# Kernel tuning notes

Hardware: AMD Instinct MI355X
Metric: run time of the kernel (lower is better)

## Reference

```python
"""One inference step of a 2-layer hybrid autoregressive decoder trunk.

Each layer applies post-norm DeepNorm residuals:
  x <- LN1(alpha*x + W_out[ mLSTM_heads(u_m) ; SSD_heads(u_s) ]),  u = x @ W_in (one combined projection)
  x <- LN2(alpha*x + ConvFFN(x))
The mixing width is split into two parallel head groups: mLSTM matrix memory (4 heads) and
Mamba-2 SSD (16 heads, 2 B/C groups). No positional encoding is used; both mixers are causal recurrences.

Inputs:
  x_prompt       (BATCH, SEQ, D_MODEL)
  x_sample       (DEC_BATCH, DEC_SEQ, D_MODEL)
  state_mlstm_C  (DEPTH, DEC_BATCH, M_HEADS, M_DK, M_DV)   stabilised matrix memory
  state_mlstm_n  (DEPTH, DEC_BATCH, M_HEADS, M_DK)         normaliser vector
  state_mlstm_m  (DEPTH, DEC_BATCH, M_HEADS)               running-max stabiliser
  state_ssm      (DEPTH, DEC_BATCH, S_HEADS, S_HEADDIM, S_STATE)
  state_ssm_conv (DEPTH, DEC_BATCH, S_CONV-1, S_CONV_DIM)  last pre-conv x/B/C rows
  state_ffn_conv (DEPTH, DEC_BATCH, FFN_CONV-1, 2*D_FF)    last up-projected rows
  weights stacked along a leading DEPTH axis.
Returns the tuple
  (y_prompt (BATCH,SEQ,D_MODEL), y_sample (DEC_BATCH,DEC_SEQ,D_MODEL),
   p_mlstm_C, p_mlstm_n, p_mlstm_m, p_ssm, p_ssm_conv, p_ffn_conv,   # leading dims (DEPTH, BATCH)
   s_mlstm_C, s_mlstm_n, s_mlstm_m, s_ssm, s_ssm_conv, s_ffn_conv)   # leading dims (DEPTH, DEC_BATCH)
each state in the layout of the corresponding state_* input.
"""
import math
import jax, jax.numpy as jnp
from jax import lax

D_MODEL = 2048
BATCH = 4
SEQ = 2048
DEPTH = 2
DEC_BATCH = 128
DEC_SEQ = 8

MIX_WIDTH = D_MODEL
M_WIDTH = MIX_WIDTH // 2
M_HEADS = 4
M_DK = M_WIDTH // M_HEADS
M_DV = M_WIDTH // M_HEADS
S_WIDTH = MIX_WIDTH - M_WIDTH
S_HEADDIM = 64
S_HEADS = S_WIDTH // S_HEADDIM
S_GROUPS = 2
S_STATE = 128
S_CONV = 4
S_CONV_DIM = S_WIDTH + 2 * S_GROUPS * S_STATE
D_FF = ((8 * D_MODEL) // 3 + 127) // 128 * 128
FFN_CONV = 3
CHUNK = 64
ALPHA = (2 * DEPTH) ** 0.25
BETA = (8 * DEPTH) ** -0.25
LN_EPS = 1e-5
GN_EPS = 1e-6
SPLIT_SIZES = (M_WIDTH, M_WIDTH, M_WIDTH, M_WIDTH, M_HEADS, M_HEADS, S_WIDTH, S_CONV_DIM, S_HEADS)
IN_DIM = M_WIDTH * 4 + M_HEADS * 2 + S_WIDTH + S_CONV_DIM + S_HEADS


def split_columns(u, sizes):
    idx = []
    acc = 0
    for s in sizes[:-1]:
        acc += s
        idx.append(acc)
    return jnp.split(u, idx, axis=-1)


def layer_norm(x, g, b):
    xf = x.astype(jnp.float32)
    mu = jnp.mean(xf, axis=-1, keepdims=True)
    var = jnp.mean(jnp.square(xf - mu), axis=-1, keepdims=True)
    return ((xf - mu) * lax.rsqrt(var + LN_EPS) * g + b).astype(x.dtype)


def causal_dwconv(xp, w, bias):
    K = w.shape[0]
    T = xp.shape[1] - K + 1
    out = xp[:, 0:T] * w[0]
    for j in range(1, K):
        out = out + xp[:, j:j + T] * w[j]
    return out + bias


def chunk_len(T):
    return CHUNK if T % CHUNK == 0 else T


def to_chunks(a, L):
    B, T = a.shape[0], a.shape[1]
    return jnp.moveaxis(a.reshape((B, T // L, L) + a.shape[2:]), 1, 0)


def from_chunks(a):
    nc, B, L = a.shape[0], a.shape[1], a.shape[2]
    return jnp.moveaxis(a, 0, 1).reshape((B, nc * L) + a.shape[3:])


def mlstm_chunk(carry, inp):
    C, n, m = carry
    q, k, v, ig, lf = inp
    L = q.shape[1]
    causal = jnp.tril(jnp.ones((L, L), dtype=bool))[None, :, :, None]
    b = jnp.cumsum(lf, axis=1)
    log_w = jnp.where(causal, b[:, :, None, :] - b[:, None, :, :] + ig[:, None, :, :], -jnp.inf)
    log_inter = b + m[:, None, :]
    m_t = jnp.maximum(log_inter, jnp.max(log_w, axis=2))
    w_intra = jnp.exp(log_w - m_t[:, :, None, :])
    w_inter = jnp.exp(log_inter - m_t)
    s = jnp.einsum('bthd,bshd->btsh', q, k) * w_intra
    num = jnp.einsum('btsh,bshe->bthe', s, v) + w_inter[..., None] * jnp.einsum('bthd,bhde->bthe', q, C)
    den = jnp.sum(s, axis=2) + w_inter * jnp.einsum('bthd,bhd->bth', q, n)
    h = num / jnp.maximum(jnp.abs(den), jnp.exp(-m_t))[..., None]
    m_end = m_t[:, -1]
    w_end = jnp.exp(b[:, -1:, :] - b + ig - m_end[:, None, :])
    decay = jnp.exp(b[:, -1] + m - m_end)
    C_new = decay[..., None, None] * C + jnp.einsum('bsh,bshd,bshe->bhde', w_end, k, v)
    n_new = decay[..., None] * n + jnp.einsum('bsh,bshd->bhd', w_end, k)
    return (C_new, n_new, m_end), h


def mlstm_mixer(q, k, v, o_pre, i_pre, f_pre, b_i, b_f, norm_w, C0, n0, m0):
    f32 = jnp.float32
    B, T = q.shape[0], q.shape[1]
    q = q.reshape(B, T, M_HEADS, M_DK).astype(f32)
    k = k.reshape(B, T, M_HEADS, M_DK).astype(f32) * (M_DK ** -0.5)
    v = v.reshape(B, T, M_HEADS, M_DV).astype(f32)
    ig = (i_pre + b_i).astype(f32)
    lf = jax.nn.log_sigmoid((f_pre + b_f).astype(f32))
    L = chunk_len(T)
    xs = (to_chunks(q, L), to_chunks(k, L), to_chunks(v, L), to_chunks(ig, L), to_chunks(lf, L))
    (C, n, m), h = lax.scan(mlstm_chunk, (C0.astype(f32), n0.astype(f32), m0.astype(f32)), xs)
    h = from_chunks(h)
    mu = jnp.mean(h, axis=-1, keepdims=True)
    var = jnp.mean(jnp.square(h - mu), axis=-1, keepdims=True)
    hn = ((h - mu) * lax.rsqrt(var + GN_EPS)).reshape(B, T, M_WIDTH) * norm_w.astype(f32)
    out = hn * jax.nn.sigmoid(o_pre.astype(f32))
    return out, C, n, m


def ssd_chunk(S, inp):
    xs, dt, a, Bm, Cm = inp
    L = xs.shape[1]
    causal = jnp.tril(jnp.ones((L, L), dtype=bool))[None, :, :, None, None]
    b = jnp.cumsum(a, axis=1)
    decay = jnp.exp(jnp.where(causal, b[:, :, None] - b[:, None], -jnp.inf))
    cb = jnp.einsum('btgn,bsgn->btsg', Cm, Bm)
    mw = cb[..., None] * decay * dt[:, None]
    y = jnp.einsum('btsgh,bsghp->btghp', mw, xs) + jnp.exp(b)[..., None] * jnp.einsum('btgn,bghpn->btghp', Cm, S)
    w_end = jnp.exp(b[:, -1:] - b) * dt
    S_new = jnp.exp(b[:, -1])[..., None, None] * S + jnp.einsum('bsgh,bsgn,bsghp->bghpn', w_end, Bm, xs)
    return S_new, y


def ssd_mixer(z, xbc, dt_pre, conv_w, conv_b, dt_bias, A_log, D_skip, norm_w, S0, conv0):
    f32 = jnp.float32
    B, T = z.shape[0], z.shape[1]
    HG = S_HEADS // S_GROUPS
    xp = jnp.concatenate([conv0.astype(xbc.dtype), xbc], axis=1)
    conv_new = xp[:, -(S_CONV - 1):]
    xbc = jax.nn.silu(causal_dwconv(xp, conv_w, conv_b)).astype(f32)
    xs, Bm, Cm = jnp.split(xbc, [S_WIDTH, S_WIDTH + S_GROUPS * S_STATE], axis=-1)
    xs = xs.reshape(B, T, S_GROUPS, HG, S_HEADDIM)
    Bm = Bm.reshape(B, T, S_GROUPS, S_STATE)
    Cm = Cm.reshape(B, T, S_GROUPS, S_STATE)
    dt = jax.nn.softplus(dt_pre.astype(f32) + dt_bias.astype(f32)).reshape(B, T, S_GROUPS, HG)
    A = -jnp.exp(A_log.astype(f32)).reshape(S_GROUPS, HG)
    a = dt * A
    L = chunk_len(T)
    S0 = S0.astype(f32).reshape(B, S_GROUPS, HG, S_HEADDIM, S_STATE)
    inp = (to_chunks(xs, L), to_chunks(dt, L), to_chunks(a, L), to_chunks(Bm, L), to_chunks(Cm, L))
    S, y = lax.scan(ssd_chunk, S0, inp)
    y = from_chunks(y) + D_skip.astype(f32).reshape(S_GROUPS, HG)[..., None] * xs
    g = (y.reshape(B, T, S_WIDTH) * jax.nn.silu(z.astype(f32))).reshape(B, T, S_GROUPS, S_WIDTH // S_GROUPS)
    g = g * lax.rsqrt(jnp.mean(jnp.square(g), axis=-1, keepdims=True) + GN_EPS)
    out = g.reshape(B, T, S_WIDTH) * norm_w.astype(f32)
    return out, S.reshape(B, S_HEADS, S_HEADDIM, S_STATE), conv_new


def conv_ffn(x, w_up, conv_w, conv_b, w_down, buf):
    up = x @ w_up
    xp = jnp.concatenate([buf.astype(up.dtype), up], axis=1)
    buf_new = xp[:, -(FFN_CONV - 1):]
    c = causal_dwconv(xp, conv_w, conv_b)
    g, val = jnp.split(c, 2, axis=-1)
    return (jax.nn.silu(g) * val) @ w_down, buf_new


def layer(x, st, p):
    C0, n0, m0, S0, sconv0, fconv0 = st
    (w_in, b_i, b_f, m_norm_w, s_conv_w, s_conv_b, dt_bias, A_log, D_skip, s_norm_w, w_out,
     ln1_g, ln1_b, w_up, f_conv_w, f_conv_b, w_down, ln2_g, ln2_b) = p
    u = x @ w_in
    q, k, v, o_pre, i_pre, f_pre, z, xbc, dt_pre = split_columns(u, SPLIT_SIZES)
    h_m, C, n, m = mlstm_mixer(q, k, v, o_pre, i_pre, f_pre, b_i, b_f, m_norm_w, C0, n0, m0)
    h_s, S, sconv = ssd_mixer(z, xbc, dt_pre, s_conv_w, s_conv_b, dt_bias, A_log, D_skip, s_norm_w, S0, sconv0)
    mix = jnp.concatenate([h_m, h_s], axis=-1).astype(x.dtype) @ w_out
    x = layer_norm(ALPHA * x + mix, ln1_g, ln1_b)
    f, fconv = conv_ffn(x, w_up, f_conv_w, f_conv_b, w_down, fconv0)
    x = layer_norm(ALPHA * x + f, ln2_g, ln2_b)
    return x, (C, n, m, S, sconv, fconv)


def trunk(x, states, params):
    new = [[] for _ in states]
    for l in range(DEPTH):
        st_l = tuple(s[l] for s in states)
        p_l = tuple(w[l] for w in params)
        x, ns = layer(x, st_l, p_l)
        for j in range(len(ns)):
            new[j].append(ns[j])
    return x, tuple(jnp.stack(a, axis=0) for a in new)


def setup_inputs(seed: int = 0) -> dict:
    key = jax.random.key(seed)
    ks = iter(jax.random.split(key, 40))
    f32 = jnp.float32

    def nrm(shape, scale):
        return scale * jax.random.normal(next(ks), shape, f32)

    x_prompt = nrm((BATCH, SEQ, D_MODEL), 1.0)
    x_sample = nrm((DEC_BATCH, DEC_SEQ, D_MODEL), 1.0)
    state_mlstm_C = nrm((DEPTH, DEC_BATCH, M_HEADS, M_DK, M_DV), 0.5)
    state_mlstm_n = nrm((DEPTH, DEC_BATCH, M_HEADS, M_DK), 0.5)
    state_mlstm_m = nrm((DEPTH, DEC_BATCH, M_HEADS), 1.0)
    state_ssm = nrm((DEPTH, DEC_BATCH, S_HEADS, S_HEADDIM, S_STATE), 0.5)
    state_ssm_conv = nrm((DEPTH, DEC_BATCH, S_CONV - 1, S_CONV_DIM), 1.0)
    state_ffn_conv = nrm((DEPTH, DEC_BATCH, FFN_CONV - 1, 2 * D_FF), 1.0)
    w_in = nrm((DEPTH, D_MODEL, IN_DIM), D_MODEL ** -0.5)
    mlstm_b_i = nrm((DEPTH, M_HEADS), 0.1)
    mlstm_b_f = jnp.linspace(3.0, 6.0, M_HEADS, dtype=f32)[None, :] + nrm((DEPTH, M_HEADS), 0.1)
    mlstm_norm_w = 1.0 + nrm((DEPTH, M_WIDTH), 0.02)
    ssm_conv_w = nrm((DEPTH, S_CONV, S_CONV_DIM), S_CONV ** -0.5)
    ssm_conv_b = nrm((DEPTH, S_CONV_DIM), 0.02)
    dt0 = jnp.exp(jax.random.uniform(next(ks), (DEPTH, S_HEADS), f32, math.log(1e-3), math.log(1e-1)))
    ssm_dt_bias = dt0 + jnp.log(-jnp.expm1(-dt0))
    ssm_A_log = jnp.log(jax.random.uniform(next(ks), (DEPTH, S_HEADS), f32, 1.0, 16.0))
    ssm_D = 1.0 + nrm((DEPTH, S_HEADS), 0.1)
    ssm_norm_w = 1.0 + nrm((DEPTH, S_WIDTH), 0.02)
    w_out = nrm((DEPTH, MIX_WIDTH, D_MODEL), BETA * MIX_WIDTH ** -0.5)
    ln1_g = 1.0 + nrm((DEPTH, D_MODEL), 0.02)
    ln1_b = nrm((DEPTH, D_MODEL), 0.02)
    ffn_w_up = nrm((DEPTH, D_MODEL, 2 * D_FF), D_MODEL ** -0.5)
    ffn_conv_w = nrm((DEPTH, FFN_CONV, 2 * D_FF), FFN_CONV ** -0.5)
    ffn_conv_b = nrm((DEPTH, 2 * D_FF), 0.02)
    ffn_w_down = nrm((DEPTH, D_FF, D_MODEL), BETA * D_FF ** -0.5)
    ln2_g = 1.0 + nrm((DEPTH, D_MODEL), 0.02)
    ln2_b = nrm((DEPTH, D_MODEL), 0.02)
    return {'x_prompt': x_prompt, 'x_sample': x_sample,
            'state_mlstm_C': state_mlstm_C, 'state_mlstm_n': state_mlstm_n, 'state_mlstm_m': state_mlstm_m,
            'state_ssm': state_ssm, 'state_ssm_conv': state_ssm_conv, 'state_ffn_conv': state_ffn_conv,
            'w_in': w_in, 'mlstm_b_i': mlstm_b_i, 'mlstm_b_f': mlstm_b_f, 'mlstm_norm_w': mlstm_norm_w,
            'ssm_conv_w': ssm_conv_w, 'ssm_conv_b': ssm_conv_b, 'ssm_dt_bias': ssm_dt_bias,
            'ssm_A_log': ssm_A_log, 'ssm_D': ssm_D, 'ssm_norm_w': ssm_norm_w, 'w_out': w_out,
            'ln1_g': ln1_g, 'ln1_b': ln1_b, 'ffn_w_up': ffn_w_up, 'ffn_conv_w': ffn_conv_w,
            'ffn_conv_b': ffn_conv_b, 'ffn_w_down': ffn_w_down, 'ln2_g': ln2_g, 'ln2_b': ln2_b}


def reference(x_prompt, x_sample, state_mlstm_C, state_mlstm_n, state_mlstm_m, state_ssm, state_ssm_conv,
              state_ffn_conv, w_in, mlstm_b_i, mlstm_b_f, mlstm_norm_w, ssm_conv_w, ssm_conv_b, ssm_dt_bias,
              ssm_A_log, ssm_D, ssm_norm_w, w_out, ln1_g, ln1_b, ffn_w_up, ffn_conv_w, ffn_conv_b,
              ffn_w_down, ln2_g, ln2_b):
    params = (w_in, mlstm_b_i, mlstm_b_f, mlstm_norm_w, ssm_conv_w, ssm_conv_b, ssm_dt_bias, ssm_A_log,
              ssm_D, ssm_norm_w, w_out, ln1_g, ln1_b, ffn_w_up, ffn_conv_w, ffn_conv_b, ffn_w_down,
              ln2_g, ln2_b)
    f32 = jnp.float32
    B = x_prompt.shape[0]
    zero_states = (jnp.zeros((DEPTH, B, M_HEADS, M_DK, M_DV), f32),
                   jnp.zeros((DEPTH, B, M_HEADS, M_DK), f32),
                   jnp.zeros((DEPTH, B, M_HEADS), f32),
                   jnp.zeros((DEPTH, B, S_HEADS, S_HEADDIM, S_STATE), f32),
                   jnp.zeros((DEPTH, B, S_CONV - 1, S_CONV_DIM), x_prompt.dtype),
                   jnp.zeros((DEPTH, B, FFN_CONV - 1, 2 * D_FF), x_prompt.dtype))
    y_prompt, (p_C, p_n, p_m, p_ssm, p_sconv, p_fconv) = trunk(x_prompt, zero_states, params)
    past = (state_mlstm_C, state_mlstm_n, state_mlstm_m, state_ssm, state_ssm_conv, state_ffn_conv)
    y_sample, (s_C, s_n, s_m, s_ssm, s_sconv, s_fconv) = trunk(x_sample, past, params)
    return (y_prompt, y_sample, p_C, p_n, p_m, p_ssm, p_sconv, p_fconv,
            s_C, s_n, s_m, s_ssm, s_sconv, s_fconv)
```

## Files before the change

kernel.hip:

```cpp
#include <hip/hip_runtime.h>
#include <hip/hip_cooperative_groups.h>
#include <cstdio>
namespace cg = cooperative_groups;

#ifndef MK_MULTI
#define MK_MULTI 0
#endif
#ifndef PROBE_REP
#define PROBE_REP -99
#endif
#ifndef PROBE_SYNCS
#define PROBE_SYNCS 0
#endif

#define DEV __device__ __forceinline__
#define LAS __attribute__((address_space(3)))
typedef unsigned short bf16_t;
typedef short bf16x8 __attribute__((ext_vector_type(8)));
typedef float f32x4 __attribute__((ext_vector_type(4)));
typedef float f32x2 __attribute__((ext_vector_type(2)));
typedef unsigned u32x4 __attribute__((ext_vector_type(4)));
typedef unsigned u32x2 __attribute__((ext_vector_type(2)));

constexpr int D = 2048, NPR = 8192, NSM = 1024, NTOK = 9216, INP = 6912, IN_DIM = 6680, DFF = 5504, DFF2 = 11008;
constexpr int UQ = 0, UK = 1024, UV = 2048, UO = 3072, UZ = 4096, UXS = 5120, UIG = 6656, UFG = 6660, UDT = 6664;
constexpr int NTHR = 512;
constexpr int LDS_BYTES = 136 * 1024;
constexpr float ALPHA = 1.41421356237309515f;

constexpr size_t O_YP = 0;
constexpr size_t O_YS = O_YP + (size_t)4 * 2048 * 2048;
constexpr size_t O_PC = O_YS + (size_t)128 * 8 * 2048;
constexpr size_t O_PN = O_PC + (size_t)2 * 4 * 4 * 256 * 256;
constexpr size_t O_PM = O_PN + (size_t)2 * 4 * 4 * 256;
constexpr size_t O_PS = O_PM + (size_t)2 * 4 * 4;
constexpr size_t O_PSC = O_PS + (size_t)2 * 4 * 16 * 64 * 128;
constexpr size_t O_PFC = O_PSC + (size_t)2 * 4 * 3 * 1536;
constexpr size_t O_SC = O_PFC + (size_t)2 * 4 * 2 * DFF2;
constexpr size_t O_SN = O_SC + (size_t)2 * 128 * 4 * 256 * 256;
constexpr size_t O_SM = O_SN + (size_t)2 * 128 * 4 * 256;
constexpr size_t O_SS = O_SM + (size_t)2 * 128 * 4;
constexpr size_t O_SSC = O_SS + (size_t)2 * 128 * 16 * 64 * 128;
constexpr size_t O_SFC = O_SSC + (size_t)2 * 128 * 3 * 1536;

constexpr size_t WS_WIN = 0;
constexpr size_t WS_WOUT = WS_WIN + (size_t)2 * INP * D * 2;
constexpr size_t WS_WUP = WS_WOUT + (size_t)2 * D * D * 2;
constexpr size_t WS_WDN = WS_WUP + (size_t)2 * DFF2 * D * 2;
constexpr size_t WS_XB = WS_WDN + (size_t)2 * D * DFF * 2;
constexpr size_t WS_XF = WS_XB + (size_t)NTOK * D * 2;
constexpr size_t WS_U = WS_XF + (size_t)NTOK * D * 4;
constexpr size_t WS_MIXIN = WS_U + (size_t)NTOK * INP * 2;
constexpr size_t WS_MIXF = WS_MIXIN + (size_t)NTOK * D * 2;
constexpr size_t WS_UP = WS_MIXF + (size_t)NTOK * D * 4;
constexpr size_t WS_ACT = WS_UP + (size_t)NTOK * DFF2 * 2;
constexpr size_t WS_PART = WS_ACT + (size_t)NTOK * DFF * 2;
constexpr size_t WS_SMALL = WS_PART + (size_t)8 * NSM * D * 4;
constexpr size_t WS_DBUF = WS_UP;
constexpr size_t WS_SBUF = WS_UP + (size_t)512 * 65536 * 4;
constexpr size_t WS_CT = WS_ACT;
constexpr size_t WS_ST = WS_ACT + (size_t)512 * 65536 * 2;
static_assert(WS_SBUF + (size_t)2048 * 8192 * 4 <= WS_ACT, "alias");
static_assert(WS_ST + (size_t)2048 * 8192 * 2 <= WS_PART, "alias");
constexpr size_t WS_NLOC = WS_SMALL;
constexpr size_t WS_NST = WS_NLOC + (size_t)512 * 256 * 4;
constexpr size_t WS_GSTAT = WS_NST + (size_t)512 * 256 * 4;
constexpr size_t WS_MST = WS_GSTAT + 4096;
constexpr size_t WS_SBSUM = WS_MST + 4096;
constexpr size_t WS_BAR = WS_SBSUM + 8192;
constexpr size_t WS_END = WS_BAR + 16384;

struct P {
    const float* x_prompt; const float* x_sample; const float* st_C; const float* st_n; const float* st_m; const float* st_ssm; const float* st_sconv; const float* st_fconv;
    const float* w_in; const float* b_i; const float* b_f; const float* m_norm_w; const float* s_conv_w; const float* s_conv_b; const float* dt_bias; const float* A_log; const float* D_skip;
    const float* s_norm_w; const float* w_out; const float* ln1_g; const float* ln1_b; const float* w_up; const float* f_conv_w; const float* f_conv_b; const float* w_down; const float* ln2_g; const float* ln2_b;
    float* out; unsigned char* ws; int ph_lo, ph_hi;
};

DEV float bf2f(bf16_t v) { return __uint_as_float(((unsigned)v) << 16); }
DEV bf16_t f2bf(float f) { unsigned u = __float_as_uint(f); u += 0x7FFFu + ((u >> 16) & 1u); return (bf16_t)(u >> 16); }
DEV unsigned pk2(float lo, float hi) { return (unsigned)f2bf(lo) | ((unsigned)f2bf(hi) << 16); }
DEV float bflo(unsigned w) { return __uint_as_float(w << 16); }
DEV float bfhi(unsigned w) { return __uint_as_float(w & 0xffff0000u); }
DEV float sigmoidf_(float x) { return __builtin_amdgcn_rcpf(1.0f + __expf(-x)); }
DEV float siluf_(float x) { return x * sigmoidf_(x); }
DEV float softplusf_(float x) { return fmaxf(x, 0.f) + log1pf(expf(-fabsf(x))); }
DEV float logsigf_(float x) { return fminf(x, 0.f) - log1pf(expf(-fabsf(x))); }
DEV float wave_sum(float v) {
#pragma unroll
    for (int o = 32; o >= 1; o >>= 1) v += __shfl_xor(v, o);
    return v; }
DEV float wave_max(float v) {
#pragma unroll
    for (int o = 32; o >= 1; o >>= 1) v = fmaxf(v, __shfl_xor(v, o));
    return v; }
DEV float wave_incl_sum(float v, int lane) {
#pragma unroll
    for (int o = 1; o < 64; o <<= 1) { float t = __shfl_up(v, o); if (lane >= o) v += t; }
    return v; }
DEV float wave_incl_max(float v, int lane) {
#pragma unroll
    for (int o = 1; o < 64; o <<= 1) { float t = __shfl_up(v, o); if (lane >= o) v = fmaxf(v, t); }
    return v; }
DEV f32x4 mfma16(bf16x8 a, bf16x8 b, f32x4 c) { return __builtin_amdgcn_mfma_f32_16x16x32_bf16(a, b, c, 0, 0, 0); }
DEV void unpack8(uint4 x, float (&f)[8]) { f[0] = bflo(x.x); f[1] = bfhi(x.x); f[2] = bflo(x.y); f[3] = bfhi(x.y); f[4] = bflo(x.z); f[5] = bfhi(x.z); f[6] = bflo(x.w); f[7] = bfhi(x.w); }

namespace pg8 {
constexpr int BM = 256, BK = 64, HALF = 128, HTB = HALF * BK * 2, STAGE_BYTES = 8 * HTB, NXCD = 8, WGM = 8;
DEV int lds_byte(int r, int c) { const int st = (r >> 4) * 2 + (c >> 5), rr = r & 15, cc = c & 31, ob = rr * 64 + cc * 2; return st * 1024 + (ob ^ (((ob >> 9) & 1) << 5)); }
DEV void stage_rc(int b, int& R, int& C) { const int st = b / 1024, sb = b % 1024, swz = sb ^ (((sb >> 9) & 1) << 5); R = (st >> 1) * 16 + swz / 64; C = (st & 1) * 32 + (swz % 64) / 2; }
DEV int perm32(int rho) { const int n = rho >> 4, i = rho & 15; return 8 * (i >> 2) + 4 * n + (i & 3); }
struct Unit { int pm, pn, k0, nt, ks; };
struct Gemm { const bf16_t* A; const bf16_t* Bt; int M, N, K; };
struct StaticOrder {
    int nM, nN, nwg, G, c, ntk;
    DEV void init(int M, int N, int K, int G_, int c_) { nM = M / BM; nN = N / BM; nwg = nM * nN; G = G_; c = c_; ntk = K / BK; }
    DEV bool next(int i, Unit& u) const {
        const long L = (long)i * G + c; if (L >= nwg) return false;
        int wgid = (int)L; { const int q = nwg / NXCD, r = nwg % NXCD, xcd = wgid % NXCD, off = wgid / NXCD; wgid = (xcd < r ? xcd * (q + 1) : r * (q + 1) + (xcd - r) * q) + off; }
        const int nig = WGM * nN, gid = wgid / nig, fm = gid * WGM, gsz = (nM - fm) < WGM ? (nM - fm) : WGM;
        u.pm = fm + ((wgid % nig) % gsz); u.pn = (wgid % nig) / gsz; u.k0 = 0; u.nt = ntk; u.ks = -1; return true;
    }
};
struct TailSplitOrder {
    StaticOrder so; int c, ntk;
    DEV void init(int K, int c_) { so.init(NPR, D, K, 256, c_); c = c_; ntk = K / BK; }
    DEV bool next(int i, Unit& u) const {
        if (i == 0) return so.next(0, u);
        if (i > 1) return false;
        const int tt = c >> 3, ks = c & 7; u.pm = 32 + (tt >> 3); u.pn = tt & 7; u.ks = ks;
        const int pairs = ntk >> 1, base = pairs >> 3, rem = pairs & 7;
        const int p0 = ks * base + (ks < rem ? ks : rem), np = base + (ks < rem ? 1 : 0);
        u.k0 = p0 * 128; u.nt = np * 2; return true;
    }
};
DEV unsigned cvt_pk_bf16(float lo, float hi) { unsigned r; asm volatile("v_cvt_pk_bf16_f32 %0, %1, %2" : "=v"(r) : "v"(lo), "v"(hi)); return r; }
struct EpiF32 {
    static constexpr bool PERM = false;
    float* C; int ldc; float* part;
    DEV void operator()(const f32x4 (&acc)[2][2][4][2], const Unit& u, int wr, int wc, int fr, int fq) const {
        const int row0 = u.pm * BM + wr * 64 + fr, col0 = u.pn * BM + wc * 32 + 4 * fq;
        float* Cb = u.ks < 0 ? C : part + (size_t)u.ks * NSM * D - (size_t)NPR * ldc;
#pragma unroll
        for (int ai = 0; ai < 2; ++ai)
#pragma unroll
            for (int m = 0; m < 4; ++m) { float* rowp = Cb + (size_t)(row0 + ai * HALF + m * 16) * ldc + col0;
#pragma unroll
                for (int bj = 0; bj < 2; ++bj)
#pragma unroll
                    for (int n = 0; n < 2; ++n) *(f32x4*)(rowp + bj * HALF + n * 16) = acc[ai][bj][m][n]; }
    }
};
struct EpiBf16 {
    static constexpr bool PERM = true;
    bf16_t* O; int ldc;
    DEV void operator()(const f32x4 (&acc)[2][2][4][2], const Unit& u, int wr, int wc, int fr, int fq) const {
        const int row0 = u.pm * BM + wr * 64 + fr; const int col0 = u.pn * BM + wc * 32 + 8 * fq;
#pragma unroll
        for (int ai = 0; ai < 2; ++ai)
#pragma unroll
            for (int m = 0; m < 4; ++m) { bf16_t* rowp = O + (size_t)(row0 + ai * HALF + m * 16) * ldc + col0;
#pragma unroll
                for (int bj = 0; bj < 2; ++bj) { const f32x4 v0 = acc[ai][bj][m][0], v1 = acc[ai][bj][m][1];
                    u32x4 w; w.x = cvt_pk_bf16(v0[0], v0[1]); w.y = cvt_pk_bf16(v0[2], v0[3]); w.z = cvt_pk_bf16(v1[0], v1[1]); w.w = cvt_pk_bf16(v1[2], v1[3]);
                    *(u32x4*)(rowp + bj * HALF) = w; } }
    }
};

template <class Epi, class Sched>
DEV void gemm_phase(LAS unsigned char* lds, const Gemm g, const Sched& S, const Epi& E) {
    int tid_ = threadIdx.x; asm volatile("" : "+v"(tid_)); const int tid = tid_, wid = __builtin_amdgcn_readfirstlane(tid >> 6), lane = tid & 63, wr = wid >> 2, wc = wid & 3, fr = lane & 15, fq = lane >> 4;
    const int K = g.K;
    unsigned voffA[2], voffB[2];
#pragma unroll
    for (int i = 0; i < 2; ++i) { int R, C; stage_rc(tid * 16 + i * 8192, R, C); const int Rb = Epi::PERM ? ((R & ~31) + perm32(R & 31)) : R;
        voffA[i] = (unsigned)(R * K + C) * 2u; voffB[i] = (unsigned)(Rb * K + C) * 2u; }
    const size_t kstep = (size_t)(BK * 2);
    const size_t hstep = (size_t)HALF * K * 2;
    const size_t tstep = 2 * hstep;
    const unsigned ldsw = (unsigned)wid * 1024u;
    const int aoff = lds_byte(wr * 64 + fr, fq * 8), boff = lds_byte(wc * 32 + fr, fq * 8);
#define PG8_SA(b, h) (((b) * 2 + (h)) * HTB)
#define PG8_SB(b, h) ((4 + (b) * 2 + (h)) * HTB)
#define PG8_STAGE(bufoff, gbase, voff) do { _Pragma("unroll") for (int _i = 0; _i < 2; ++_i) \
        __builtin_amdgcn_global_load_lds((const unsigned*)((const char*)(gbase) + (voff)[_i]), (LAS unsigned*)(lds + (bufoff) + ldsw + _i * 8192), 16, 0, 0); } while (0)
#define PG8_LDA(dst, b, h) do { _Pragma("unroll") for (int m = 0; m < 4; ++m) _Pragma("unroll") for (int k = 0; k < 2; ++k) dst[m][k] = *(const LAS bf16x8*)(lds + PG8_SA(b, h) + aoff + m * 2048 + k * 1024); } while (0)
#define PG8_LDB(dst, b, h) do { _Pragma("unroll") for (int n = 0; n < 2; ++n) _Pragma("unroll") for (int k = 0; k < 2; ++k) dst[n][k] = *(const LAS bf16x8*)(lds + PG8_SB(b, h) + boff + n * 2048 + k * 1024); } while (0)
#define PG8_MMA(ai, bj, At, Bt) do { __builtin_amdgcn_s_setprio(1); _Pragma("unroll") for (int m = 0; m < 4; ++m) _Pragma("unroll") for (int n = 0; n < 2; ++n) _Pragma("unroll") for (int k = 0; k < 2; ++k) \
        acc[ai][bj][m][n] = __builtin_amdgcn_mfma_f32_16x16x32_bf16(Bt[n][k], At[m][k], acc[ai][bj][m][n], 0, 0, 0); __builtin_amdgcn_s_setprio(0); } while (0)
#define PG8_WAIT_V(n) asm volatile("s_waitcnt vmcnt(" #n ")" ::: "memory")
#define PG8_WAIT_L(n) asm volatile("s_waitcnt lgkmcnt(" #n ")" ::: "memory")
#define PG8_BAR __builtin_amdgcn_s_barrier()
#define PG8_SCHED __builtin_amdgcn_sched_barrier(0)
    Unit cur, nxt; int ui = 0;
    if (!S.next(0, cur)) return;
    f32x4 acc[2][2][4][2];
#pragma unroll
    for (int a = 0; a < 2; ++a)
#pragma unroll
        for (int b = 0; b < 2; ++b)
#pragma unroll
            for (int m = 0; m < 4; ++m)
#pragma unroll
                for (int n = 0; n < 2; ++n) acc[a][b][m][n] = (f32x4){0.f, 0.f, 0.f, 0.f};
    bf16x8 At[4][2], B0[2][2], B1[2][2];
    const char* cA = (const char*)g.A + (size_t)cur.pm * tstep + (size_t)cur.k0 * 2; const char* cB = (const char*)g.Bt + (size_t)cur.pn * tstep + (size_t)cur.k0 * 2;
    PG8_STAGE(PG8_SB(0, 0), cB, voffB); PG8_STAGE(PG8_SA(0, 0), cA, voffA); PG8_STAGE(PG8_SB(0, 1), cB + hstep, voffB); PG8_STAGE(PG8_SA(0, 1), cA + hstep, voffA);
    if (wr == 1) PG8_BAR;
    PG8_WAIT_V(4); PG8_BAR;
    PG8_STAGE(PG8_SB(1, 0), cB + kstep, voffB); PG8_STAGE(PG8_SA(1, 0), cA + kstep, voffA); PG8_STAGE(PG8_SB(1, 1), cB + hstep + kstep, voffB);
    PG8_WAIT_V(6); PG8_BAR;
    for (;;) {
        const bool has_next = S.next(ui + 1, nxt);
        const char* nA = has_next ? (const char*)g.A + (size_t)nxt.pm * tstep + (size_t)nxt.k0 * 2 : cA; const char* nB = has_next ? (const char*)g.Bt + (size_t)nxt.pn * tstep + (size_t)nxt.k0 * 2 : cB;
        const int nt = cur.nt;
        for (int t = 0; t < nt; t += 2) {
            const bool last = (t == nt - 2);
            const char* a1 = cA + (size_t)(t + 1) * kstep;
            const char* a2 = last ? nA : cA + (size_t)(t + 2) * kstep; const char* b2 = last ? nB : cB + (size_t)(t + 2) * kstep;
            const char* a3 = a2 + kstep; const char* b3 = b2 + kstep;
            PG8_LDB(B0, 0, 0); PG8_SCHED; PG8_LDA(At, 0, 0); PG8_STAGE(PG8_SA(1, 1), a1 + hstep, voffA);
            PG8_WAIT_L(8); PG8_BAR; PG8_WAIT_L(0); PG8_MMA(0, 0, At, B0); PG8_BAR; PG8_SCHED;
            PG8_LDB(B1, 0, 1); PG8_STAGE(PG8_SB(0, 0), b2, voffB);
            PG8_BAR; PG8_WAIT_L(0); PG8_MMA(0, 1, At, B1); PG8_BAR;
            PG8_LDA(At, 0, 1); PG8_STAGE(PG8_SA(0, 0), a2, voffA);
            PG8_BAR; PG8_WAIT_L(0); PG8_MMA(1, 0, At, B0); PG8_BAR; PG8_SCHED;
            PG8_STAGE(PG8_SB(0, 1), b2 + hstep, voffB);
            PG8_WAIT_V(6); PG8_BAR; PG8_MMA(1, 1, At, B1); PG8_BAR;
            PG8_LDB(B0, 1, 0); PG8_SCHED; PG8_LDA(At, 1, 0); PG8_STAGE(PG8_SA(0, 1), a2 + hstep, voffA);
            PG8_WAIT_L(8); PG8_BAR; PG8_WAIT_L(0); PG8_MMA(0, 0, At, B0); PG8_BAR; PG8_SCHED;
            PG8_LDB(B1, 1, 1); PG8_STAGE(PG8_SB(1, 0), b3, voffB);
            PG8_BAR; PG8_WAIT_L(0); PG8_MMA(0, 1, At, B1); PG8_BAR;
            PG8_LDA(At, 1, 1); PG8_STAGE(PG8_SA(1, 0), a3, voffA);
            PG8_BAR; PG8_WAIT_L(0); PG8_MMA(1, 0, At, B0); PG8_BAR; PG8_SCHED;
            PG8_STAGE(PG8_SB(1, 1), b3 + hstep, voffB);
            PG8_WAIT_V(6); PG8_BAR; PG8_MMA(1, 1, At, B1); PG8_BAR;
        }
        E(acc, cur, wr, wc, fr, fq);
        if (!has_next) break;
#pragma unroll
        for (int a = 0; a < 2; ++a)
#pragma unroll
            for (int b = 0; b < 2; ++b)
#pragma unroll
                for (int m = 0; m < 4; ++m)
#pragma unroll
                    for (int n = 0; n < 2; ++n) acc[a][b][m][n] = (f32x4){0.f, 0.f, 0.f, 0.f};
        cur = nxt; cA = nA; cB = nB; ++ui;
    }
    PG8_WAIT_V(0);
    if (wr == 0) PG8_BAR;
    PG8_BAR;
#undef PG8_SA
#undef PG8_SB
#undef PG8_STAGE
#undef PG8_LDA
#undef PG8_LDB
#undef PG8_MMA
#undef PG8_WAIT_V
#undef PG8_WAIT_L
#undef PG8_BAR
#undef PG8_SCHED
}
}

DEV int win_srccol(int n) { return n < 4096 ? n : (n < 6656 ? n + 8 : (n < 6664 ? n - 2560 : (n < 6680 ? n : -1))); }
DEV void transpose_tile(const float* __restrict__ src, int srcN, bf16_t* __restrict__ dst, int K, int n0, int k0, int mode, float* tile) {
    const int tid = threadIdx.x;
#pragma unroll
    for (int i = 0; i < 2; ++i) {
        const int kk = (tid >> 4) + 32 * i, nn4 = (tid & 15) * 4, n = n0 + nn4;
        const int sc = mode ? win_srccol(n) : n;
        f32x4 v = (f32x4){0.f, 0.f, 0.f, 0.f};
        if (sc >= 0) v = *(const f32x4*)(src + (size_t)(k0 + kk) * srcN + sc);
        if (mode && n >= 1024 && n < 2048) v = v * 0.0625f;
        tile[kk * 65 + nn4 + 0] = v[0]; tile[kk * 65 + nn4 + 1] = v[1]; tile[kk * 65 + nn4 + 2] = v[2]; tile[kk * 65 + nn4 + 3] = v[3];
    }
    __syncthreads();
    {
        const int nn = tid >> 3, kk8 = (tid & 7) * 8;
        u32x4 w;
        w.x = pk2(tile[(kk8 + 0) * 65 + nn], tile[(kk8 + 1) * 65 + nn]); w.y = pk2(tile[(kk8 + 2) * 65 + nn], tile[(kk8 + 3) * 65 + nn]);
        w.z = pk2(tile[(kk8 + 4) * 65 + nn], tile[(kk8 + 5) * 65 + nn]); w.w = pk2(tile[(kk8 + 6) * 65 + nn], tile[(kk8 + 7) * 65 + nn]);
        *(u32x4*)(dst + (size_t)(n0 + nn) * K + k0 + kk8) = w;
    }
    __syncthreads();
}
DEV void phase_prologue(const P& p, unsigned char* lds) {
    float* tile = (float*)lds;
    constexpr int T_WIN = (INP / 64) * (D / 64), T_WOUT = (D / 64) * (D / 64), T_WUP = (DFF2 / 64) * (D / 64), T_WDN = (D / 64) * (DFF / 64);
    constexpr int T_L = T_WIN + T_WOUT + T_WUP + T_WDN, T_X = NTOK * D / 4096;
    const int total = 2 * T_L + T_X;
    for (int u = blockIdx.x; u < total; u += gridDim.x) {
        if (u < 2 * T_L) {
            const int l = u / T_L; int r = u % T_L;
            if (r < T_WIN) { const int nt = r / (D / 64), kt = r % (D / 64);
                transpose_tile(p.w_in + (size_t)l * D * IN_DIM, IN_DIM, (bf16_t*)(p.ws + WS_WIN) + (size_t)l * INP * D, D, nt * 64, kt * 64, 1, tile); }
            else if ((r -= T_WIN) < T_WOUT) { const int nt = r / (D / 64), kt = r % (D / 64);
                transpose_tile(p.w_out + (size_t)l * D * D, D, (bf16_t*)(p.ws + WS_WOUT) + (size_t)l * D * D, D, nt * 64, kt * 64, 0, tile); }
            else if ((r -= T_WOUT) < T_WUP) { const int nt = r / (D / 64), kt = r % (D / 64);
                transpose_tile(p.w_up + (size_t)l * D * DFF2, DFF2, (bf16_t*)(p.ws + WS_WUP) + (size_t)l * DFF2 * D, D, nt * 64, kt * 64, 0, tile); }
            else { r -= T_WUP; const int nt = r / (DFF / 64), kt = r % (DFF / 64);
                transpose_tile(p.w_down + (size_t)l * DFF * D, D, (bf16_t*)(p.ws + WS_WDN) + (size_t)l * D * DFF, DFF, nt * 64, kt * 64, 0, tile); }
        } else {
            const size_t e = (size_t)(u - 2 * T_L) * 4096 + threadIdx.x * 8;
            const float* s = e < (size_t)NPR * D ? p.x_prompt + e : p.x_sample + (e - (size_t)NPR * D);
            const f32x4 a = *(const f32x4*)s, b = *(const f32x4*)(s + 4);
            u32x4 w; w.x = pk2(a[0], a[1]); w.y = pk2(a[2], a[3]); w.z = pk2(b[0], b[1]); w.w = pk2(b[2], b[3]);
            *(u32x4*)((bf16_t*)(p.ws + WS_XB) + e) = w;
        }
    }
}

DEV void mlstm_local(const P& p, int l, int unit, unsigned char* lds) {
    const int bh = unit >> 5, c = unit & 31, b = bh >> 2, h = bh & 3;
    int tid_ = threadIdx.x; asm volatile("" : "+v"(tid_)); const int tid = tid_, lane = tid & 63, w = tid >> 6, fr = lane & 15, fq = lane >> 4;
    const bf16_t* U = (const bf16_t*)(p.ws + WS_U) + (size_t)(b * 2048 + c * 64) * INP;
    float* wsh = (float*)lds;
    bf16_t* KWt = (bf16_t*)(lds + 1024);
    bf16_t* Vt = KWt + 256 * 72;
    float* gstat = (float*)(p.ws + WS_GSTAT);
    if (w == 0) {
        const float ig = bf2f(U[(size_t)lane * INP + UIG + h]) + p.b_i[l * 4 + h];
        const float lf = logsigf_(bf2f(U[(size_t)lane * INP + UFG + h]) + p.b_f[l * 4 + h]);
        const float bs = wave_incl_sum(lf, lane);
        const float a = ig - bs;
        const float amax = wave_max(a);
        const float bsum = __shfl(bs, 63);
        wsh[lane] = expf(a - amax);
        if (lane == 0) { gstat[(bh * 32 + c) * 2] = bsum; gstat[(bh * 32 + c) * 2 + 1] = bsum + amax; }
    }
    __syncthreads();
#pragma unroll
    for (int i = 0; i < 4; ++i) {
        const int it = tid + 512 * i, s = it >> 5, d8 = (it & 31) * 8;
        const uint4 kv = *(const uint4*)(U + (size_t)s * INP + UK + h * 256 + d8);
        const uint4 vv = *(const uint4*)(U + (size_t)s * INP + UV + h * 256 + d8);
        const float ws_ = wsh[s];
        float kf[8]; unpack8(kv, kf);
        const unsigned vw[4] = {vv.x, vv.y, vv.z, vv.w};
#pragma unroll
        for (int j = 0; j < 8; ++j) {
            KWt[(d8 + j) * 72 + s] = f2bf(kf[j] * ws_);
            Vt[(d8 + j) * 72 + s] = (bf16_t)((j & 1) ? (vw[j >> 1] >> 16) : (vw[j >> 1] & 0xffffu));
        }
    }
    __syncthreads();
    if (tid < 256) { float a = 0.f; for (int s = 0; s < 64; ++s) a += bf2f(KWt[tid * 72 + s]); ((float*)(p.ws + WS_NLOC))[(size_t)(bh * 32 + c) * 256 + tid] = a; }
    f32x4 acc[2][16];
#pragma unroll
    for (int m = 0; m < 2; ++m)
#pragma unroll
        for (int n = 0; n < 16; ++n) acc[m][n] = (f32x4){0.f, 0.f, 0.f, 0.f};
#pragma unroll
    for (int k0 = 0; k0 < 64; k0 += 32) {
        bf16x8 a[2];
#pragma unroll
        for (int m = 0; m < 2; ++m) a[m] = *(const bf16x8*)(Vt + (32 * w + 16 * m + fr) * 72 + k0 + fq * 8);
#pragma unroll
        for (int n = 0; n < 16; ++n) {
            const bf16x8 bb = *(const bf16x8*)(KWt + (16 * n + fr) * 72 + k0 + fq * 8);
#pragma unroll
            for (int m = 0; m < 2; ++m) acc[m][n] = mfma16(a[m], bb, acc[m][n]);
        }
    }
    float* Dp = (float*)(p.ws + WS_DBUF) + (size_t)(bh * 32 + c) * 65536;
#pragma unroll
    for (int m = 0; m < 2; ++m)
#pragma unroll
        for (int n = 0; n < 16; ++n)
#pragma unroll
            for (int j = 0; j < 4; ++j) Dp[(32 * w + 16 * m + fq * 4 + j) * 256 + 16 * n + fr] = acc[m][n][j];
    __syncthreads();
}

DEV void mlstm_scan(const P& p, int l, int unit, unsigned char* lds) {
    int tid_ = threadIdx.x; asm volatile("" : "+v"(tid_)); const int bh = unit >> 4, slab = unit & 15, tid = tid_;
    float* fA = (float*)lds; float* fB = fA + 32;
    const float* gstat = (const float*)(p.ws + WS_GSTAT);
    if (tid == 0) {
        float m = 0.f;
        for (int c = 0; c < 32; ++c) {
            const float bsum = gstat[(bh * 32 + c) * 2], mloc = gstat[(bh * 32 + c) * 2 + 1];
            const float mn = fmaxf(bsum + m, mloc);
            fA[c] = expf(bsum + m - mn); fB[c] = expf(mloc - mn); m = mn;
            if (slab == 0) ((float*)(p.ws + WS_MST))[bh * 32 + c] = mn;
        }
        if (slab == 0) p.out[O_PM + l * 16 + bh] = m;
    }
    __syncthreads();
    const size_t e0 = (size_t)slab * 4096 + tid * 8;
    float run[8];
#pragma unroll
    for (int i = 0; i < 8; ++i) run[i] = 0.f;
    const float* Dp = (const float*)(p.ws + WS_DBUF) + (size_t)bh * 32 * 65536 + e0;
    bf16_t* Cp = (bf16_t*)(p.ws + WS_CT) + (size_t)bh * 32 * 65536 + e0;
    for (int c = 0; c < 32; ++c) {
        const f32x4 x0 = *(const f32x4*)(Dp + (size_t)c * 65536), x1 = *(const f32x4*)(Dp + (size_t)c * 65536 + 4);
        const float a = fA[c], bq = fB[c];
#pragma unroll
        for (int i = 0; i < 4; ++i) { run[i] = a * run[i] + bq * x0[i]; run[4 + i] = a * run[4 + i] + bq * x1[i]; }
        u32x4 wv; wv.x = pk2(run[0], run[1]); wv.y = pk2(run[2], run[3]); wv.z = pk2(run[4], run[5]); wv.w = pk2(run[6], run[7]);
        *(u32x4*)(Cp + (size_t)c * 65536) = wv;
    }
    {
        float* o = p.out + O_PC + (size_t)(l * 16 + bh) * 65536;
        const int e = (int)(e0 >> 8), d0 = (int)(e0 & 255);
#pragma unroll
        for (int i = 0; i < 8; ++i) o[(d0 + i) * 256 + e] = run[i];
    }
    if (slab == 0 && tid < 256) {
        float r = 0.f;
        const float* nl = (const float*)(p.ws + WS_NLOC) + (size_t)bh * 32 * 256 + tid;
        float* ns = (float*)(p.ws + WS_NST) + (size_t)bh * 32 * 256 + tid;
        for (int c = 0; c < 32; ++c) { r = fA[c] * r + fB[c] * nl[c * 256]; ns[c * 256] = r; }
        p.out[O_PN + (size_t)(l * 16 + bh) * 256 + tid] = r;
    }
    __syncthreads();
}

DEV void ssd_scan(const P& p, int l, int unit, unsigned char* lds) {
    int tid_ = threadIdx.x; asm volatile("" : "+v"(tid_)); const int bhd = unit >> 1, slab = unit & 1, tid = tid_;
    float* dec = (float*)lds;
    if (tid < 32) dec[tid] = expf(((const float*)(p.ws + WS_SBSUM))[bhd * 32 + tid]);
    __syncthreads();
    const size_t e0 = (size_t)slab * 4096 + tid * 8;
    float run[8];
#pragma unroll
    for (int i = 0; i < 8; ++i) run[i] = 0.f;
    const float* Sp = (const float*)(p.ws + WS_SBUF) + (size_t)bhd * 32 * 8192 + e0;
    bf16_t* Tp = (bf16_t*)(p.ws + WS_ST) + (size_t)bhd * 32 * 8192 + e0;
    for (int c = 0; c < 32; ++c) {
        const f32x4 x0 = *(const f32x4*)(Sp + (size_t)c * 8192), x1 = *(const f32x4*)(Sp + (size_t)c * 8192 + 4);
        const float a = dec[c];
#pragma unroll
        for (int i = 0; i < 4; ++i) { run[i] = a * run[i] + x0[i]; run[4 + i] = a * run[4 + i] + x1[i]; }
        u32x4 wv; wv.x = pk2(run[0], run[1]); wv.y = pk2(run[2], run[3]); wv.z = pk2(run[4], run[5]); wv.w = pk2(run[6], run[7]);
        *(u32x4*)(Tp + (size_t)c * 8192) = wv;
    }
    float* o = p.out + O_PS + (size_t)(l * 64 + bhd) * 8192 + e0;
    *(f32x4*)o = (f32x4){run[0], run[1], run[2], run[3]}; *(f32x4*)(o + 4) = (f32x4){run[4], run[5], run[6], run[7]};
    __syncthreads();
}

DEV void convstate_copy(const P& p, int l, int unit) {
    const bf16_t* Ub = (const bf16_t*)(p.ws + WS_U);
    for (int i = threadIdx.x; i < 3 * 1536; i += NTHR) {
        const int j = i / 1536, ch = i % 1536;
        if (unit < 4) p.out[O_PSC + ((size_t)(l * 4 + unit) * 3 + j) * 1536 + ch] = bf2f(Ub[(size_t)(unit * 2048 + 2045 + j) * INP + UXS + ch]);
        else { const int b = unit - 4; p.out[O_SSC + ((size_t)(l * 128 + b) * 3 + j) * 1536 + ch] = bf2f(Ub[(size_t)(NPR + b * 8 + 5 + j) * INP + UXS + ch]); }
    }
}

DEV void mlstm_out(const P& p, int l, int unit, unsigned char* lds) {
    const int bh = unit >> 5, c = unit & 31, b = bh >> 2, h = bh & 3;
    int tid_ = threadIdx.x; asm volatile("" : "+v"(tid_)); const int tid = tid_, lane = tid & 63, w = tid >> 6, fr = lane & 15, fq = lane >> 4;
    const int r0 = b * 2048 + c * 64;
    const bf16_t* U = (const bf16_t*)(p.ws + WS_U) + (size_t)r0 * INP;
    bf16_t* Qs = (bf16_t*)lds;
    bf16_t* Ks = Qs + 64 * 264;
    bf16_t* Vt = Ks + 64 * 264;
    bf16_t* Ss = Vt + 256 * 72;
    float* fl = (float*)(lds + 113664);
    float* bsh = fl; float* ash = fl + 64; float* mth = fl + 128; float* wint = fl + 192; float* rdn = fl + 256; float* qn = fl + 320; float* nprev = fl + 384; float* red = fl + 640;
    float* stat = fl + 1152;
    if (w == 0) {
        const float ig = bf2f(U[(size_t)lane * INP + UIG + h]) + p.b_i[l * 4 + h];
        const float lf = logsigf_(bf2f(U[(size_t)lane * INP + UFG + h]) + p.b_f[l * 4 + h]);
        const float bs = wave_incl_sum(lf, lane);
        const float a = ig - bs;
        const float cm = wave_incl_max(a, lane);
        const float mprev = c > 0 ? ((const float*)(p.ws + WS_MST))[bh * 32 + c - 1] : 0.f;
        const float mt = bs + fmaxf(mprev, cm);
        bsh[lane] = bs; ash[lane] = a; mth[lane] = mt; wint[lane] = expf(bs + mprev - mt);
    }
    if (tid >= 256) { const int d = tid - 256; nprev[d] = c > 0 ? ((const float*)(p.ws + WS_NST))[(size_t)(bh * 32 + c - 1) * 256 + d] : 0.f; }
#pragma unroll
    for (int i = 0; i < 4; ++i) {
        const int it = tid + 512 * i, s = it >> 5, d8 = (it & 31) * 8;
        *(uint4*)(Qs + s * 264 + d8) = *(const uint4*)(U + (size_t)s * INP + UQ + h * 256 + d8);
        *(uint4*)(Ks + s * 264 + d8) = *(const uint4*)(U + (size_t)s * INP + UK + h * 256 + d8);
        const uint4 vv = *(const uint4*)(U + (size_t)s * INP + UV + h * 256 + d8);
        const unsigned vw[4] = {vv.x, vv.y, vv.z, vv.w};
#pragma unroll
        for (int j = 0; j < 8; ++j) Vt[(d8 + j) * 72 + s] = (bf16_t)((j & 1) ? (vw[j >> 1] >> 16) : (vw[j >> 1] & 0xffffu));
    }
    __syncthreads();
    {
        const int mt_ = w >> 1, nt0 = (w & 1) * 2;
        f32x4 sacc[2] = {(f32x4){0.f, 0.f, 0.f, 0.f}, (f32x4){0.f, 0.f, 0.f, 0.f}};
#pragma unroll
        for (int k0 = 0; k0 < 256; k0 += 32) {
            const bf16x8 a = *(const bf16x8*)(Qs + (16 * mt_ + fr) * 264 + k0 + fq * 8);
#pragma unroll
            for (int n = 0; n < 2; ++n) { const bf16x8 bb = *(const bf16x8*)(Ks + (16 * (nt0 + n) + fr) * 264 + k0 + fq * 8); sacc[n] = mfma16(a, bb, sacc[n]); }
        }
#pragma unroll
        for (int n = 0; n < 2; ++n)
#pragma unroll
            for (int j = 0; j < 4; ++j) {
                const int t = 16 * mt_ + fq * 4 + j, s = 16 * (nt0 + n) + fr;
                const float val = (s <= t) ? sacc[n][j] * expf(bsh[t] - mth[t] + ash[s]) : 0.f;
                Ss[t * 72 + s] = f2bf(val);
            }
        const int t = tid >> 3, part = tid & 7;
        float a = 0.f;
        for (int d = part * 32; d < part * 32 + 32; ++d) a += bf2f(Qs[t * 264 + d]) * nprev[d];
        a += __shfl_xor(a, 1); a += __shfl_xor(a, 2); a += __shfl_xor(a, 4);
        if (part == 0) qn[t] = a;
    }
    __syncthreads();
    if (tid < 64) {
        float di = 0.f;
        for (int s = 0; s < 64; ++s) di += bf2f(Ss[tid * 72 + s]);
        const float den = di + wint[tid] * qn[tid];
        rdn[tid] = 1.0f / fmaxf(fabsf(den), expf(-mth[tid]));
    }
    const int e0 = 32 * w;
    f32x4 acc1[4][2], acc2[4][2];
#pragma unroll
    for (int m = 0; m < 4; ++m)
#pragma unroll
        for (int n = 0; n < 2; ++n) { acc1[m][n] = (f32x4){0.f, 0.f, 0.f, 0.f}; acc2[m][n] = (f32x4){0.f, 0.f, 0.f, 0.f}; }
#pragma unroll
    for (int k0 = 0; k0 < 64; k0 += 32) {
        bf16x8 a[4];
#pragma unroll
        for (int m = 0; m < 4; ++m) a[m] = *(const bf16x8*)(Ss + (16 * m + fr) * 72 + k0 + fq * 8);
#pragma unroll
        for (int n = 0; n < 2; ++n) { const bf16x8 bb = *(const bf16x8*)(Vt + (e0 + 16 * n + fr) * 72 + k0 + fq * 8);
#pragma unroll
            for (int m = 0; m < 4; ++m) acc1[m][n] = mfma16(a[m], bb, acc1[m][n]); }
    }
    if (c > 0) {
        const bf16_t* CTp = (const bf16_t*)(p.ws + WS_CT) + (size_t)(bh * 32 + c - 1) * 65536;
#pragma unroll 2
        for (int k0 = 0; k0 < 256; k0 += 32) {
            bf16x8 a[4];
#pragma unroll
            for (int m = 0; m < 4; ++m) a[m] = *(const bf16x8*)(Qs + (16 * m + fr) * 264 + k0 + fq * 8);
#pragma unroll
            for (int n = 0; n < 2; ++n) { const bf16x8 bb = *(const bf16x8*)(CTp + (size_t)(e0 + 16 * n + fr) * 256 + k0 + fq * 8);
#pragma unroll
                for (int m = 0; m < 4; ++m) acc2[m][n] = mfma16(a[m], bb, acc2[m][n]); }
        }
    }
    __syncthreads();
#pragma unroll
    for (int m = 0; m < 4; ++m)
#pragma unroll
        for (int j = 0; j < 4; ++j) {
            const int t = 16 * m + fq * 4 + j;
            const float wi = wint[t], rd = rdn[t];
            float s = 0.f;
#pragma unroll
            for (int n = 0; n < 2; ++n) { const float hv = (acc1[m][n][j] + wi * acc2[m][n][j]) * rd; acc1[m][n][j] = hv; s += hv; }
            s += __shfl_xor(s, 1); s += __shfl_xor(s, 2); s += __shfl_xor(s, 4); s += __shfl_xor(s, 8);
            if (fr == 0) red[t * 8 + w] = s;
        }
    __syncthreads();
    if (tid < 64) { float s = 0.f;
#pragma unroll
        for (int i = 0; i < 8; ++i) s += red[tid * 8 + i];
        stat[tid] = s * (1.0f / 256.0f); }
    __syncthreads();
#pragma unroll
    for (int m = 0; m < 4; ++m)
#pragma unroll
        for (int j = 0; j < 4; ++j) {
            const int t = 16 * m + fq * 4 + j;
            const float mu = stat[t];
            float s = 0.f;
#pragma unroll
            for (int n = 0; n < 2; ++n) { const float dv = acc1[m][n][j] - mu; acc1[m][n][j] = dv; s += dv * dv; }
            s += __shfl_xor(s, 1); s += __shfl_xor(s, 2); s += __shfl_xor(s, 4); s += __shfl_xor(s, 8);
            if (fr == 0) red[t * 8 + w] = s;
        }
    __syncthreads();
    if (tid < 64) { float s = 0.f;
#pragma unroll
        for (int i = 0; i < 8; ++i) s += red[tid * 8 + i];
        stat[64 + tid] = rsqrtf(s * (1.0f / 256.0f) + 1e-6f); }
    __syncthreads();
    bf16_t* MX = (bf16_t*)(p.ws + WS_MIXIN);
#pragma unroll
    for (int m = 0; m < 4; ++m)
#pragma unroll
        for (int j = 0; j < 4; ++j) {
            const int t = 16 * m + fq * 4 + j;
            const float rs = stat[64 + t];
#pragma unroll
            for (int n = 0; n < 2; ++n) {
                const int e = e0 + 16 * n + fr;
                const float o = bf2f(U[(size_t)t * INP + UO + h * 256 + e]);
                MX[(size_t)(r0 + t) * D + h * 256 + e] = f2bf(acc1[m][n][j] * rs * p.m_norm_w[l * 1024 + h * 256 + e] * sigmoidf_(o));
            }
        }
    __syncthreads();
}

DEV void ssd_conv8(const bf16_t* Urow, int tpos, const float* cw, const float* cb, int ch8, float (&o)[8]) {
    const f32x4 b0 = *(const f32x4*)(cb + ch8), b1 = *(const f32x4*)(cb + ch8 + 4);
    o[0] = b0[0]; o[1] = b0[1]; o[2] = b0[2]; o[3] = b0[3]; o[4] = b1[0]; o[5] = b1[1]; o[6] = b1[2]; o[7] = b1[3];
#pragma unroll
    for (int j = 0; j < 4; ++j) {
        const int back = 3 - j;
        if (tpos - back >= 0) {
            const uint4 x = *(const uint4*)(Urow - (size_t)back * INP + UXS + ch8);
            float xf[8]; unpack8(x, xf);
            const f32x4 w0 = *(const f32x4*)(cw + j * 1536 + ch8), w1 = *(const f32x4*)(cw + j * 1536 + ch8 + 4);
            o[0] += w0[0] * xf[0]; o[1] += w0[1] * xf[1]; o[2] += w0[2] * xf[2]; o[3] += w0[3] * xf[3];
            o[4] += w1[0] * xf[4]; o[5] += w1[1] * xf[5]; o[6] += w1[2] * xf[6]; o[7] += w1[3] * xf[7];
        }
    }
#pragma unroll
    for (int i = 0; i < 8; ++i) o[i] = siluf_(o[i]);
}

DEV void ssd_local(const P& p, int l, int unit, unsigned char* lds) {
    const int b = unit >> 6, g = (unit >> 5) & 1, c = unit & 31;
    int tid_ = threadIdx.x; asm volatile("" : "+v"(tid_)); const int tid = tid_, lane = tid & 63, w = tid >> 6, fr = lane & 15, fq = lane >> 4;
    const int r0 = b * 2048 + c * 64;
    const bf16_t* U = (const bf16_t*)(p.ws + WS_U) + (size_t)r0 * INP;
    bf16_t* XWt = (bf16_t*)lds;
    bf16_t* BmT = XWt + 512 * 72;
    float* wsh = (float*)(lds + 92160);
    {
        const int head = g * 8 + w;
        const float dt = softplusf_(bf2f(U[(size_t)lane * INP + UDT + head]) + p.dt_bias[l * 16 + head]);
        const float a = -expf(p.A_log[l * 16 + head]) * dt;
        const float bs = wave_incl_sum(a, lane);
        const float bL = __shfl(bs, 63);
        wsh[w * 64 + lane] = expf(bL - bs) * dt;
        if (lane == 0) ((float*)(p.ws + WS_SBSUM))[(b * 16 + head) * 32 + c] = bL;
    }
    __syncthreads();
    const float* cw = p.s_conv_w + (size_t)l * 4 * 1536; const float* cb = p.s_conv_b + (size_t)l * 1536;
    for (int i = 0; i < 10; ++i) {
        const int it = tid + 512 * i, tlo = it & 7, gsub = (it >> 3) & 7, blk = it >> 6, tb = blk & 7, gb = blk >> 3;
        const int t = tb * 8 + tlo, gidx = gb * 8 + gsub;
        const int ch8 = gidx < 64 ? g * 512 + gidx * 8 : 1024 + g * 128 + (gidx - 64) * 8;
        float v[8];
        ssd_conv8(U + (size_t)t * INP, c * 64 + t, cw, cb, ch8, v);
        if (gidx < 64) { const float sc = wsh[(gidx >> 3) * 64 + t];
#pragma unroll
            for (int k = 0; k < 8; ++k) XWt[(gidx * 8 + k) * 72 + t] = f2bf(v[k] * sc); }
        else {
#pragma unroll
            for (int k = 0; k < 8; ++k) BmT[((gidx - 64) * 8 + k) * 72 + t] = f2bf(v[k]); }
    }
    __syncthreads();
    f32x4 acc[4][8];
#pragma unroll
    for (int m = 0; m < 4; ++m)
#pragma unroll
        for (int n = 0; n < 8; ++n) acc[m][n] = (f32x4){0.f, 0.f, 0.f, 0.f};
#pragma unroll
    for (int k0 = 0; k0 < 64; k0 += 32) {
        bf16x8 a[4];
#pragma unroll
        for (int m = 0; m < 4; ++m) a[m] = *(const bf16x8*)(XWt + (64 * w + 16 * m + fr) * 72 + k0 + fq * 8);
#pragma unroll
        for (int n = 0; n < 8; ++n) { const bf16x8 bb = *(const bf16x8*)(BmT + (16 * n + fr) * 72 + k0 + fq * 8);
#pragma unroll
            for (int m = 0; m < 4; ++m) acc[m][n] = mfma16(a[m], bb, acc[m][n]); }
    }
    float* Sp = (float*)(p.ws + WS_SBUF) + (size_t)((b * 16 + g * 8 + w) * 32 + c) * 8192;
#pragma unroll
    for (int m = 0; m < 4; ++m)
#pragma unroll
        for (int n = 0; n < 8; ++n)
#pragma unroll
            for (int j = 0; j < 4; ++j) Sp[(16 * m + fq * 4 + j) * 128 + 16 * n + fr] = acc[m][n][j];
    __syncthreads();
}

DEV void ssd_out(const P& p, int l, int unit, unsigned char* lds) {
    const int b = unit >> 6, g = (unit >> 5) & 1, c = unit & 31;
    int tid_ = threadIdx.x; asm volatile("" : "+v"(tid_)); const int tid = tid_, lane = tid & 63, w = tid >> 6, fr = lane & 15, fq = lane >> 4;
    const int r0 = b * 2048 + c * 64;
    const bf16_t* U = (const bf16_t*)(p.ws + WS_U) + (size_t)r0 * INP;
    bf16_t* XsT = (bf16_t*)lds;
    bf16_t* Bm = XsT + 512 * 72;
    bf16_t* Cm = Bm + 64 * 136;
    float* CB = (float*)(lds + 108544);
    float* bsh = (float*)(lds + 125952);
    float* dtsh = bsh + 512;
    float* red = dtsh + 512;
    float* stat = red + 512;
    const int head = g * 8 + w;
    {
        const float dt = softplusf_(bf2f(U[(size_t)lane * INP + UDT + head]) + p.dt_bias[l * 16 + head]);
        const float a = -expf(p.A_log[l * 16 + head]) * dt;
        const float bs = wave_incl_sum(a, lane);
        bsh[w * 64 + lane] = bs; dtsh[w * 64 + lane] = dt;
    }
    const float* cw = p.s_conv_w + (size_t)l * 4 * 1536; const float* cb = p.s_conv_b + (size_t)l * 1536;
    for (int i = 0; i < 12; ++i) {
        const int it = tid + 512 * i, tlo = it & 7, gsub = (it >> 3) & 7, blk = it >> 6, tb = blk & 7, gb = blk >> 3;
        const int t = tb * 8 + tlo, gidx = gb * 8 + gsub;
        const int ch8 = gidx < 64 ? g * 512 + gidx * 8 : (gidx < 80 ? 1024 + g * 128 + (gidx - 64) * 8 : 1280 + g * 128 + (gidx - 80) * 8);
        float v[8];
        ssd_conv8(U + (size_t)t * INP, c * 64 + t, cw, cb, ch8, v);
        if (gidx < 64) {
#pragma unroll
            for (int k = 0; k < 8; ++k) XsT[(gidx * 8 + k) * 72 + t] = f2bf(v[k]); }
        else {
            u32x4 wv; wv.x = pk2(v[0], v[1]); wv.y = pk2(v[2], v[3]); wv.z = pk2(v[4], v[5]); wv.w = pk2(v[6], v[7]);
            if (gidx < 80) *(u32x4*)(Bm + t * 136 + (gidx - 64) * 8) = wv; else *(u32x4*)(Cm + t * 136 + (gidx - 80) * 8) = wv; }
    }
    __syncthreads();
    {
        const int mt_ = w >> 1, nt0 = (w & 1) * 2;
        f32x4 cacc[2] = {(f32x4){0.f, 0.f, 0.f, 0.f}, (f32x4){0.f, 0.f, 0.f, 0.f}};
#pragma unroll
        for (int k0 = 0; k0 < 128; k0 += 32) {
            const bf16x8 a = *(const bf16x8*)(Cm + (16 * mt_ + fr) * 136 + k0 + fq * 8);
#pragma unroll
            for (int n = 0; n < 2; ++n) { const bf16x8 bb = *(const bf16x8*)(Bm + (16 * (nt0 + n) + fr) * 136 + k0 + fq * 8); cacc[n] = mfma16(a, bb, cacc[n]); }
        }
#pragma unroll
        for (int n = 0; n < 2; ++n)
#pragma unroll
            for (int j = 0; j < 4; ++j) CB[(16 * mt_ + fq * 4 + j) * 68 + 16 * (nt0 + n) + fr] = cacc[n][j];
    }
    __syncthreads();
    f32x4 acc1[4][4], acc2[4][4];
#pragma unroll
    for (int m = 0; m < 4; ++m)
#pragma unroll
        for (int n = 0; n < 4; ++n) { acc1[m][n] = (f32x4){0.f, 0.f, 0.f, 0.f}; acc2[m][n] = (f32x4){0.f, 0.f, 0.f, 0.f}; }
#pragma unroll
    for (int m = 0; m < 4; ++m)
#pragma unroll
        for (int ks = 0; ks < 2; ++ks) {
            if (ks * 32 > 16 * m + 15) continue;
            const int t = 16 * m + fr, s0 = 32 * ks + fq * 8;
            const float bt = bsh[w * 64 + t];
            const f32x4 c0 = *(const f32x4*)(CB + t * 68 + s0), c1 = *(const f32x4*)(CB + t * 68 + s0 + 4);
            float mv[8];
#pragma unroll
            for (int i = 0; i < 8; ++i) { const int s = s0 + i; const float cv = i < 4 ? c0[i & 3] : c1[i & 3];
                mv[i] = (s <= t) ? cv * expf(bt - bsh[w * 64 + s]) * dtsh[w * 64 + s] : 0.f; }
            union { u32x4 u; bf16x8 v; } af;
            af.u.x = pk2(mv[0], mv[1]); af.u.y = pk2(mv[2], mv[3]); af.u.z = pk2(mv[4], mv[5]); af.u.w = pk2(mv[6], mv[7]);
#pragma unroll
            for (int n = 0; n < 4; ++n) { const bf16x8 bb = *(const bf16x8*)(XsT + (64 * w + 16 * n + fr) * 72 + 32 * ks + fq * 8); acc1[m][n] = mfma16(af.v, bb, acc1[m][n]); }
        }
    if (c > 0) {
        const bf16_t* STp = (const bf16_t*)(p.ws + WS_ST) + (size_t)((b * 16 + head) * 32 + c - 1) * 8192;
#pragma unroll
        for (int k0 = 0; k0 < 128; k0 += 32) {
            bf16x8 a[4];
#pragma unroll
            for (int m = 0; m < 4; ++m) a[m] = *(const bf16x8*)(Cm + (16 * m + fr) * 136 + k0 + fq * 8);
#pragma unroll
            for (int n = 0; n < 4; ++n) { const bf16x8 bb = *(const bf16x8*)(STp + (16 * n + fr) * 128 + k0 + fq * 8);
#pragma unroll
                for (int m = 0; m < 4; ++m) acc2[m][n] = mfma16(a[m], bb, acc2[m][n]); }
        }
    }
    const float dsk = p.D_skip[l * 16 + head];
#pragma unroll
    for (int m = 0; m < 4; ++m)
#pragma unroll
        for (int j = 0; j < 4; ++j) {
            const int t = 16 * m + fq * 4 + j;
            const float eb = expf(bsh[w * 64 + t]);
            float s = 0.f;
#pragma unroll
            for (int n = 0; n < 4; ++n) {
                const int pp = 16 * n + fr;
                const float y = acc1[m][n][j] + eb * acc2[m][n][j] + dsk * bf2f(XsT[(64 * w + pp) * 72 + t]);
                const float z = bf2f(U[(size_t)t * INP + UZ + g * 512 + w * 64 + pp]);
                const float gt = y * siluf_(z);
                acc1[m][n][j] = gt; s += gt * gt;
            }
            s += __shfl_xor(s, 1); s += __shfl_xor(s, 2); s += __shfl_xor(s, 4); s += __shfl_xor(s, 8);
            if (fr == 0) red[t * 8 + w] = s;
        }
    __syncthreads();
    if (tid < 64) { float s = 0.f;
#pragma unroll
        for (int i = 0; i < 8; ++i) s += red[tid * 8 + i];
        stat[tid] = rsqrtf(s * (1.0f / 512.0f) + 1e-6f); }
    __syncthreads();
    bf16_t* MX = (bf16_t*)(p.ws + WS_MIXIN);
#pragma unroll
    for (int m = 0; m < 4; ++m)
#pragma unroll
        for (int j = 0; j < 4; ++j) {
            const int t = 16 * m + fq * 4 + j;
            const float rs = stat[t];
#pragma unroll
            for (int n = 0; n < 4; ++n) {
                const int ch = g * 512 + w * 64 + 16 * n + fr;
                MX[(size_t)(r0 + t) * D + 1024 + ch] = f2bf(acc1[m][n][j] * rs * p.s_norm_w[l * 1024 + ch]);
            }
        }
    __syncthreads();
}

DEV void smp_mlstm(const P& p, int l, int unit, unsigned char* lds) {
    const int b = unit >> 2, h = unit & 3;
    int tid_ = threadIdx.x; asm volatile("" : "+v"(tid_)); const int tid = tid_, lane = tid & 63, w = tid >> 6;
    const int r0 = NPR + b * 8;
    const bf16_t* U = (const bf16_t*)(p.ws + WS_U) + (size_t)r0 * INP;
    float* qn = (float*)lds; float* kn = qn + 2048; float* vn = kn + 2048; float* qT = vn + 2048; float* kwT = qT + 2048; float* sc = kwT + 2048; float* red = sc + 256;
    const size_t sidx = (size_t)(l * 128 + b) * 4 + h;
    const float* C0 = p.st_C + sidx * 65536; const float* n0 = p.st_n + sidx * 256;
    float* Cout = p.out + O_SC + sidx * 65536;
    if (tid == 0) {
        const float m0 = p.st_m[sidx];
        float bs = 0.f, cm = -INFINITY, mt = 0.f;
        for (int t = 0; t < 8; ++t) {
            const float ig = bf2f(U[(size_t)t * INP + UIG + h]) + p.b_i[l * 4 + h];
            const float lf = logsigf_(bf2f(U[(size_t)t * INP + UFG + h]) + p.b_f[l * 4 + h]);
            bs += lf; const float a = ig - bs; cm = fmaxf(cm, a); mt = bs + fmaxf(m0, cm);
            sc[32 + t] = mt; sc[t] = expf(bs + m0 - mt); sc[40 + t] = a; sc[48 + t] = bs;
        }
        for (int s = 0; s < 8; ++s) sc[16 + s] = expf(bs + sc[40 + s] - mt);
        sc[24] = expf(bs + m0 - mt);
        p.out[O_SM + sidx] = mt;
    }
    __syncthreads();
#pragma unroll
    for (int i = 0; i < 4; ++i) {
        const int idx = tid + 512 * i, t = idx >> 8, d = idx & 255;
        const float q = bf2f(U[(size_t)t * INP + UQ + h * 256 + d]), k = bf2f(U[(size_t)t * INP + UK + h * 256 + d]), v = bf2f(U[(size_t)t * INP + UV + h * 256 + d]);
        qn[t * 256 + d] = q; kn[t * 256 + d] = k; vn[t * 256 + d] = v; qT[d * 8 + t] = q; kwT[d * 8 + t] = k * sc[16 + t];
    }
    __syncthreads();
    {
        const int t = w;
        const f32x4 qv = *(const f32x4*)(qn + t * 256 + lane * 4);
        float dot[9];
#pragma unroll
        for (int s = 0; s < 8; ++s) { const f32x4 kv = *(const f32x4*)(kn + s * 256 + lane * 4); dot[s] = qv[0] * kv[0] + qv[1] * kv[1] + qv[2] * kv[2] + qv[3] * kv[3]; }
        { const f32x4 nv = *(const f32x4*)(n0 + lane * 4); dot[8] = qv[0] * nv[0] + qv[1] * nv[1] + qv[2] * nv[2] + qv[3] * nv[3]; }
#pragma unroll
        for (int s = 0; s < 9; ++s) dot[s] = wave_sum(dot[s]);
        float den = 0.f;
#pragma unroll
        for (int s = 0; s < 8; ++s) { const float sv = (s <= t) ? dot[s] * expf(sc[48 + t] - sc[32 + t] + sc[40 + s]) : 0.f; den += sv; if (lane == 0) sc[64 + t * 8 + s] = sv; }
        den += sc[t] * dot[8];
        if (lane == 0) sc[8 + t] = 1.0f / fmaxf(fabsf(den), expf(-sc[32 + t]));
    }
    if (tid < 256) {
        float a = sc[24] * n0[tid];
#pragma unroll
        for (int s = 0; s < 8; ++s) a += kwT[tid * 8 + s];
        p.out[O_SN + sidx * 256 + tid] = a;
    }
    const int e4 = lane * 4;
    f32x4 num[8], vv[8];
#pragma unroll
    for (int t = 0; t < 8; ++t) { num[t] = (f32x4){0.f, 0.f, 0.f, 0.f}; vv[t] = *(const f32x4*)(vn + t * 256 + e4); }
    const float decay = sc[24];
#pragma unroll 4
    for (int i = 0; i < 32; ++i) {
        const int d = w + 8 * i;
        const f32x4 cc = *(const f32x4*)(C0 + (size_t)d * 256 + e4);
        const f32x4 q0 = *(const f32x4*)(qT + d * 8), q1 = *(const f32x4*)(qT + d * 8 + 4), k0 = *(const f32x4*)(kwT + d * 8), k1 = *(const f32x4*)(kwT + d * 8 + 4);
        f32x4 cn = cc * decay;
#pragma unroll
        for (int t = 0; t < 4; ++t) { num[t] += cc * q0[t]; num[4 + t] += cc * q1[t]; cn += vv[t] * k0[t]; cn += vv[4 + t] * k1[t]; }
        *(f32x4*)(Cout + (size_t)d * 256 + e4) = cn;
    }
#pragma unroll
    for (int t = 0; t < 8; ++t) *(f32x4*)(red + (w * 8 + t) * 256 + e4) = num[t];
    __syncthreads();
    {
        const int t = w;
        f32x4 hv = (f32x4){0.f, 0.f, 0.f, 0.f};
#pragma unroll
        for (int ww = 0; ww < 8; ++ww) hv += *(const f32x4*)(red + (ww * 8 + t) * 256 + e4);
        hv = hv * sc[t];
#pragma unroll
        for (int s = 0; s < 8; ++s) hv += vv[s] * sc[64 + t * 8 + s];
        hv = hv * sc[8 + t];
        const float mu = wave_sum(hv[0] + hv[1] + hv[2] + hv[3]) * (1.0f / 256.0f);
        const f32x4 dv = hv - mu;
        const float var = wave_sum(dv[0] * dv[0] + dv[1] * dv[1] + dv[2] * dv[2] + dv[3] * dv[3]) * (1.0f / 256.0f);
        const float rs = rsqrtf(var + 1e-6f);
        const uint2 ov = *(const uint2*)(U + (size_t)t * INP + UO + h * 256 + e4);
        const f32x4 nw = *(const f32x4*)(p.m_norm_w + l * 1024 + h * 256 + e4);
        const float o0 = dv[0] * rs * nw[0] * sigmoidf_(bflo(ov.x)), o1 = dv[1] * rs * nw[1] * sigmoidf_(bfhi(ov.x));
        const float o2 = dv[2] * rs * nw[2] * sigmoidf_(bflo(ov.y)), o3 = dv[3] * rs * nw[3] * sigmoidf_(bfhi(ov.y));
        u32x2 wv; wv.x = pk2(o0, o1); wv.y = pk2(o2, o3);
        *(u32x2*)((bf16_t*)(p.ws + WS_MIXIN) + (size_t)(r0 + t) * D + h * 256 + e4) = wv;
    }
    __syncthreads();
}

DEV void smp_ssd(const P& p, int l, int unit, unsigned char* lds) {
    const int b = unit >> 1, g = unit & 1;
    int tid_ = threadIdx.x; asm volatile("" : "+v"(tid_)); const int tid = tid_, lane = tid & 63, w = tid >> 6, fr = lane & 15, fq = lane >> 4;
    const int r0 = NPR + b * 8;
    const bf16_t* U = (const bf16_t*)(p.ws + WS_U) + (size_t)r0 * INP;
    float* xs = (float*)lds;
    float* xwT = xs + 4096;
    float* Bmf = xwT + 4096;
    float* CBs = Bmf + 1024;
    float* bsh = CBs + 64;
    float* dtsh = bsh + 64;
    float* bLs = dtsh + 64;
    float* MW = bLs + 64;
    float* red = MW + 512;
    float* stat = red + 64;
    bf16_t* Cmb = (bf16_t*)(stat + 64);
    if (tid < 64) {
        const int hd = tid >> 3, t = tid & 7, head = g * 8 + hd;
        const float A = -expf(p.A_log[l * 16 + head]), dtb = p.dt_bias[l * 16 + head];
        float bs = 0.f, bL = 0.f, dtt = 0.f;
        for (int s = 0; s < 8; ++s) { const float dt = softplusf_(bf2f(U[(size_t)s * INP + UDT + head]) + dtb); bL += dt * A; if (s <= t) bs += dt * A; if (s == t) dtt = dt; }
        bsh[hd * 8 + t] = bs; dtsh[hd * 8 + t] = dtt; if (t == 0) bLs[hd] = bL;
    }
    for (int i = tid; i < 8 * 136 / 2; i += NTHR) ((unsigned*)(Cmb + 8 * 136))[i] = 0u;
    const float* cw = p.s_conv_w + (size_t)l * 4 * 1536; const float* cb = p.s_conv_b + (size_t)l * 1536;
    const float* cv0 = p.st_sconv + (size_t)(l * 128 + b) * 3 * 1536;
    for (int i = 0; i < 2; ++i) {
        const int it = tid + 512 * i;
        if (it < 768) {
            const int t = it / 96, gidx = it % 96;
            const int ch8 = gidx < 64 ? g * 512 + gidx * 8 : (gidx < 80 ? 1024 + g * 128 + (gidx - 64) * 8 : 1280 + g * 128 + (gidx - 80) * 8);
            float o[8];
            { const f32x4 b0 = *(const f32x4*)(cb + ch8), b1 = *(const f32x4*)(cb + ch8 + 4); o[0] = b0[0]; o[1] = b0[1]; o[2] = b0[2]; o[3] = b0[3]; o[4] = b1[0]; o[5] = b1[1]; o[6] = b1[2]; o[7] = b1[3]; }
#pragma unroll
            for (int j = 0; j < 4; ++j) {
                const int idx = t + j;
                float xf[8];
                if (idx < 3) { const f32x4 a0 = *(const f32x4*)(cv0 + idx * 1536 + ch8), a1 = *(const f32x4*)(cv0 + idx * 1536 + ch8 + 4);
                    xf[0] = a0[0]; xf[1] = a0[1]; xf[2] = a0[2]; xf[3] = a0[3]; xf[4] = a1[0]; xf[5] = a1[1]; xf[6] = a1[2]; xf[7] = a1[3]; }
                else { const uint4 x = *(const uint4*)(U + (size_t)(idx - 3) * INP + UXS + ch8); unpack8(x, xf); }
                const f32x4 w0 = *(const f32x4*)(cw + j * 1536 + ch8), w1 = *(const f32x4*)(cw + j * 1536 + ch8 + 4);
                o[0] += w0[0] * xf[0]; o[1] += w0[1] * xf[1]; o[2] += w0[2] * xf[2]; o[3] += w0[3] * xf[3];
                o[4] += w1[0] * xf[4]; o[5] += w1[1] * xf[5]; o[6] += w1[2] * xf[6]; o[7] += w1[3] * xf[7];
            }
#pragma unroll
            for (int k = 0; k < 8; ++k) o[k] = siluf_(o[k]);
            if (gidx < 64) {
#pragma unroll
                for (int k = 0; k < 8; ++k) xs[t * 512 + gidx * 8 + k] = o[k]; }
            else if (gidx < 80) {
#pragma unroll
                for (int k = 0; k < 8; ++k) Bmf[t * 128 + (gidx - 64) * 8 + k] = o[k]; }
            else { u32x4 wv; wv.x = pk2(o[0], o[1]); wv.y = pk2(o[2], o[3]); wv.z = pk2(o[4], o[5]); wv.w = pk2(o[6], o[7]); *(u32x4*)(Cmb + t * 136 + (gidx - 80) * 8) = wv; }
        }
    }
    __syncthreads();
#pragma unroll
    for (int i = 0; i < 8; ++i) {
        const int idx = tid + 512 * i, hp = idx >> 3, s = idx & 7, hd = hp >> 6;
        xwT[hp * 8 + s] = xs[s * 512 + hp] * expf(bLs[hd] - bsh[hd * 8 + s]) * dtsh[hd * 8 + s];
    }
    if (tid < 64) {
        const int t = tid >> 3, s = tid & 7; float a = 0.f;
        for (int n = 0; n < 128; ++n) a += bf2f(Cmb[t * 136 + n]) * Bmf[s * 128 + n];
        CBs[t * 8 + s] = a;
    }
    __syncthreads();
    { const int hd = tid >> 6, t = (tid >> 3) & 7, s = tid & 7;
      MW[tid] = (s <= t) ? CBs[t * 8 + s] * expf(bsh[hd * 8 + t] - bsh[hd * 8 + s]) * dtsh[hd * 8 + s] : 0.f; }
    __syncthreads();
    const int head = g * 8 + w;
    const size_t sidx = (size_t)(l * 128 + b) * 16 + head;
    const float* S0 = p.st_ssm + sidx * 8192; float* So = p.out + O_SS + sidx * 8192;
    const float dA = expf(bLs[w]);
    f32x4 acc[4];
#pragma unroll
    for (int nt = 0; nt < 4; ++nt) {
        acc[nt] = (f32x4){0.f, 0.f, 0.f, 0.f};
        const int pp = 16 * nt + fr;
        const f32x4 xw0 = *(const f32x4*)(xwT + (64 * w + pp) * 8), xw1 = *(const f32x4*)(xwT + (64 * w + pp) * 8 + 4);
#pragma unroll 1
        for (int ks = 0; ks < 4; ++ks) {
            const int n0 = 32 * ks + fq * 8;
            const f32x4 s0 = *(const f32x4*)(S0 + pp * 128 + n0), s1 = *(const f32x4*)(S0 + pp * 128 + n0 + 4);
            union { u32x4 u; bf16x8 v; } bfr;
            bfr.u.x = pk2(s0[0], s0[1]); bfr.u.y = pk2(s0[2], s0[3]); bfr.u.z = pk2(s1[0], s1[1]); bfr.u.w = pk2(s1[2], s1[3]);
            const bf16x8 af = *(const bf16x8*)(Cmb + fr * 136 + n0);
            acc[nt] = mfma16(af, bfr.v, acc[nt]);
            f32x4 o0 = s0 * dA, o1 = s1 * dA;
#pragma unroll
            for (int s = 0; s < 8; ++s) {
                const float xv = s < 4 ? xw0[s & 3] : xw1[s & 3];
                const f32x4 bm0 = *(const f32x4*)(Bmf + s * 128 + n0), bm1 = *(const f32x4*)(Bmf + s * 128 + n0 + 4);
                o0 += bm0 * xv; o1 += bm1 * xv;
            }
            *(f32x4*)(So + pp * 128 + n0) = o0; *(f32x4*)(So + pp * 128 + n0 + 4) = o1;
        }
    }
    const float dsk = p.D_skip[l * 16 + head];
    float gts[4][4];
#pragma unroll
    for (int j = 0; j < 4; ++j) {
        const int t = (fq & 1) * 4 + j;
        const float eb = expf(bsh[w * 8 + t]);
        float ssq = 0.f;
#pragma unroll
        for (int nt = 0; nt < 4; ++nt) {
            const int hp = 64 * w + 16 * nt + fr;
            float y = eb * acc[nt][j] + dsk * xs[t * 512 + hp];
#pragma unroll
            for (int s = 0; s < 8; ++s) y += MW[(w * 8 + t) * 8 + s] * xs[s * 512 + hp];
            const float z = bf2f(U[(size_t)t * INP + UZ + g * 512 + hp]);
            const float gt = y * siluf_(z);
            gts[nt][j] = gt; ssq += gt * gt;
        }
        ssq += __shfl_xor(ssq, 1); ssq += __shfl_xor(ssq, 2); ssq += __shfl_xor(ssq, 4); ssq += __shfl_xor(ssq, 8);
        if (fr == 0 && fq < 2) red[t * 8 + w] = ssq;
    }
    __syncthreads();
    if (tid < 8) { float s = 0.f;
#pragma unroll
        for (int i = 0; i < 8; ++i) s += red[tid * 8 + i];
        stat[tid] = rsqrtf(s * (1.0f / 512.0f) + 1e-6f); }
    __syncthreads();
    if (fq < 2) {
        bf16_t* MX = (bf16_t*)(p.ws + WS_MIXIN);
#pragma unroll
        for (int j = 0; j < 4; ++j) {
            const int t = fq * 4 + j;
#pragma unroll
            for (int nt = 0; nt < 4; ++nt) {
                const int ch = g * 512 + 64 * w + 16 * nt + fr;
                MX[(size_t)(r0 + t) * D + 1024 + ch] = f2bf(gts[nt][j] * stat[t] * p.s_norm_w[l * 1024 + ch]);
            }
        }
    }
    __syncthreads();
}

DEV void phase_ln(const P& p, int l, int which) {
    const int lane = threadIdx.x & 63, w = threadIdx.x >> 6;
    const float* gam = (which ? p.ln2_g : p.ln1_g) + l * D; const float* bet = (which ? p.ln2_b : p.ln1_b) + l * D;
    const float* mix = (const float*)(p.ws + WS_MIXF);
    float* xf = (float*)(p.ws + WS_XF); bf16_t* xb = (bf16_t*)(p.ws + WS_XB);
    const bool first = (l == 0 && which == 0), lastp = (l == 1 && which == 1), split = (gridDim.x == 256);
    for (int r = blockIdx.x * 8 + w; r < NTOK; r += gridDim.x * 8) {
        const float* src = first ? (r < NPR ? p.x_prompt + (size_t)r * D : p.x_sample + (size_t)(r - NPR) * D) : xf + (size_t)r * D;
        float* dst = lastp ? p.out + (size_t)r * D : xf + (size_t)r * D;
        f32x4 y[8]; float s = 0.f;
#pragma unroll
        for (int i = 0; i < 8; ++i) { const int cidx = i * 256 + lane * 4;
            f32x4 mv;
            if (split && r >= NPR) { const float* pp = (const float*)(p.ws + WS_PART) + (size_t)(r - NPR) * D + cidx; mv = *(const f32x4*)pp;
#pragma unroll
                for (int k = 1; k < 8; ++k) mv += *(const f32x4*)(pp + (size_t)k * NSM * D); }
            else mv = *(const f32x4*)(mix + (size_t)r * D + cidx);
            y[i] = *(const f32x4*)(src + cidx) * ALPHA + mv; s += (y[i][0] + y[i][1]) + (y[i][2] + y[i][3]); }
        const float mu = wave_sum(s) * (1.0f / D);
        float q = 0.f;
#pragma unroll
        for (int i = 0; i < 8; ++i) { y[i] = y[i] - mu; q += (y[i][0] * y[i][0] + y[i][1] * y[i][1]) + (y[i][2] * y[i][2] + y[i][3] * y[i][3]); }
        const float rs = rsqrtf(wave_sum(q) * (1.0f / D) + 1e-5f);
#pragma unroll
        for (int i = 0; i < 8; ++i) { const int cidx = i * 256 + lane * 4;
            const f32x4 o = y[i] * rs * *(const f32x4*)(gam + cidx) + *(const f32x4*)(bet + cidx);
            *(f32x4*)(dst + cidx) = o;
            u32x2 wv; wv.x = pk2(o[0], o[1]); wv.y = pk2(o[2], o[3]);
            *(u32x2*)(xb + (size_t)r * D + cidx) = wv; }
    }
}

DEV void phase_ffn_gate(const P& p, int l) {
    const bf16_t* up = (const bf16_t*)(p.ws + WS_UP); bf16_t* act = (bf16_t*)(p.ws + WS_ACT);
    const float* fw = p.f_conv_w + (size_t)l * 3 * DFF2; const float* fb = p.f_conv_b + (size_t)l * DFF2;
    const int total = (NTOK / 8) * (DFF / 8);
    for (int it = blockIdx.x * NTHR + threadIdx.x; it < total; it += gridDim.x * NTHR) {
        const int rb = it / (DFF / 8), j8 = (it % (DFF / 8)) * 8, r0 = rb * 8;
        const bool smp = r0 >= NPR; const int t0 = smp ? 0 : (r0 & 2047); const int sb = (r0 - NPR) >> 3;
        float wg[3][8], wv[3][8], bg[8], bv[8];
#pragma unroll
        for (int k = 0; k < 3; ++k) {
            const f32x4 a0 = *(const f32x4*)(fw + k * DFF2 + j8), a1 = *(const f32x4*)(fw + k * DFF2 + j8 + 4), c0 = *(const f32x4*)(fw + k * DFF2 + DFF + j8), c1 = *(const f32x4*)(fw + k * DFF2 + DFF + j8 + 4);
#pragma unroll
            for (int i = 0; i < 4; ++i) { wg[k][i] = a0[i]; wg[k][4 + i] = a1[i]; wv[k][i] = c0[i]; wv[k][4 + i] = c1[i]; }
        }
        { const f32x4 a0 = *(const f32x4*)(fb + j8), a1 = *(const f32x4*)(fb + j8 + 4), c0 = *(const f32x4*)(fb + DFF + j8), c1 = *(const f32x4*)(fb + DFF + j8 + 4);
#pragma unroll
          for (int i = 0; i < 4; ++i) { bg[i] = a0[i]; bg[4 + i] = a1[i]; bv[i] = c0[i]; bv[4 + i] = c1[i]; } }
        float g0[8], g1[8], v0[8], v1[8];
        if (t0 > 0) {
            unpack8(*(const uint4*)(up + (size_t)(r0 - 2) * DFF2 + j8), g0); unpack8(*(const uint4*)(up + (size_t)(r0 - 2) * DFF2 + DFF + j8), v0);
            unpack8(*(const uint4*)(up + (size_t)(r0 - 1) * DFF2 + j8), g1); unpack8(*(const uint4*)(up + (size_t)(r0 - 1) * DFF2 + DFF + j8), v1);
        } else if (smp) {
            const float* bp = p.st_fconv + (size_t)(l * 128 + sb) * 2 * DFF2;
            const f32x4 a0 = *(const f32x4*)(bp + j8), a1 = *(const f32x4*)(bp + j8 + 4), c0 = *(const f32x4*)(bp + DFF + j8), c1 = *(const f32x4*)(bp + DFF + j8 + 4);
            const f32x4 d0 = *(const f32x4*)(bp + DFF2 + j8), d1 = *(const f32x4*)(bp + DFF2 + j8 + 4), e0 = *(const f32x4*)(bp + DFF2 + DFF + j8), e1 = *(const f32x4*)(bp + DFF2 + DFF + j8 + 4);
#pragma unroll
            for (int i = 0; i < 4; ++i) { g0[i] = a0[i]; g0[4 + i] = a1[i]; v0[i] = c0[i]; v0[4 + i] = c1[i]; g1[i] = d0[i]; g1[4 + i] = d1[i]; v1[i] = e0[i]; v1[4 + i] = e1[i]; }
        } else {
#pragma unroll
            for (int i = 0; i < 8; ++i) { g0[i] = 0.f; g1[i] = 0.f; v0[i] = 0.f; v1[i] = 0.f; }
        }
#pragma unroll
        for (int rr = 0; rr < 8; ++rr) {
            float g2[8], v2[8];
            unpack8(*(const uint4*)(up + (size_t)(r0 + rr) * DFF2 + j8), g2); unpack8(*(const uint4*)(up + (size_t)(r0 + rr) * DFF2 + DFF + j8), v2);
            float o[8];
#pragma unroll
            for (int i = 0; i < 8; ++i) {
                const float ag = bg[i] + wg[0][i] * g0[i] + wg[1][i] * g1[i] + wg[2][i] * g2[i];
                const float av = bv[i] + wv[0][i] * v0[i] + wv[1][i] * v1[i] + wv[2][i] * v2[i];
                o[i] = ag * __builtin_amdgcn_rcpf(1.0f + __expf(-ag)) * av;
                g0[i] = g1[i]; g1[i] = g2[i]; v0[i] = v1[i]; v1[i] = v2[i];
            }
            u32x4 wv4; wv4.x = pk2(o[0], o[1]); wv4.y = pk2(o[2], o[3]); wv4.z = pk2(o[4], o[5]); wv4.w = pk2(o[6], o[7]);
            *(u32x4*)(act + (size_t)(r0 + rr) * DFF + j8) = wv4;
        }
    }
    const int tot2 = 132 * 2 * (DFF2 / 8);
    for (int it = blockIdx.x * NTHR + threadIdx.x; it < tot2; it += gridDim.x * NTHR) {
        const int c8 = (it % (DFF2 / 8)) * 8, rr = it / (DFF2 / 8), j = rr & 1, sq = rr >> 1;
        float* o; size_t row;
        if (sq < 4) { o = p.out + O_PFC + ((size_t)(l * 4 + sq) * 2 + j) * DFF2 + c8; row = (size_t)sq * 2048 + 2046 + j; }
        else { const int b = sq - 4; o = p.out + O_SFC + ((size_t)(l * 128 + b) * 2 + j) * DFF2 + c8; row = (size_t)NPR + b * 8 + 6 + j; }
        float xf[8]; unpack8(*(const uint4*)(up + row * DFF2 + c8), xf);
        *(f32x4*)o = (f32x4){xf[0], xf[1], xf[2], xf[3]}; *(f32x4*)(o + 4) = (f32x4){xf[4], xf[5], xf[6], xf[7]};
    }
}


#define XB_TMO      128
#define XB_XCNT(j)  (256  + 64 * (j))
#define XB_XSUB(j)  (1280 + 64 * (j))
#define XB_XGEN(j)  (2304 + 64 * (j))
#define XB_TOP      3328
#define XB_TOPGEN   3392
#define XCD_BAR_WORDS 3456
#define XB_SPIN_CAP (1u << 20)
DEV unsigned xb_ld(unsigned* p)              { return __hip_atomic_load(p, __ATOMIC_RELAXED, __HIP_MEMORY_SCOPE_AGENT); }
DEV unsigned xb_add(unsigned* p, unsigned v) { return __hip_atomic_fetch_add(p, v, __ATOMIC_RELAXED, __HIP_MEMORY_SCOPE_AGENT); }
DEV unsigned xb_xcc_id() { return (unsigned)__builtin_amdgcn_s_getreg((3 << 11) | 20) & 0xFu; }
#define XB_SPIN(cond, bar) do { unsigned _sp = 0; while (cond) { __builtin_amdgcn_s_sleep(1); \
    if ((++_sp & 255u) == 0u) { if (xb_ld(&(bar)[XB_TMO])) break; if (_sp > XB_SPIN_CAP) { atomicAdd(&(bar)[XB_TMO], 1u); break; } } } } while (0)
struct XcdBarrier { unsigned* bar; unsigned x; volatile LAS unsigned* st; };
DEV XcdBarrier xcd_barrier_post(unsigned* bar, volatile LAS unsigned* st) {
    XcdBarrier b; b.bar = bar; b.x = xb_xcc_id(); b.st = st;
    if (threadIdx.x == 0) (void)xb_add(&bar[XB_XCNT(b.x)], 1u);
    return b;
}
DEV void xcd_barrier_complete(unsigned* bar, unsigned x, unsigned& nloc, unsigned& nx) {
    const unsigned G = gridDim.x * gridDim.y * gridDim.z;
    unsigned sum, cnt, mine, sp = 0u;
    for (;;) {
        sum = 0u; cnt = 0u; mine = 0u;
#pragma unroll
        for (unsigned j = 0; j < 16; ++j) { const unsigned c = xb_ld(&bar[XB_XCNT(j)]); sum += c; cnt += (c > 0u) ? 1u : 0u; mine = (j == x) ? c : mine; }
        if (sum == G) break;
        __builtin_amdgcn_s_sleep(1);
        if ((++sp & 255u) == 0u) { if (xb_ld(&bar[XB_TMO])) break; if (sp > XB_SPIN_CAP) { atomicAdd(&bar[XB_TMO], 1u); break; } }
    }
    nloc = mine > 0u ? mine : 1u; nx = cnt > 0u ? cnt : 1u;
}
DEV void xcd_barrier(const XcdBarrier& b) {
    asm volatile("s_waitcnt vmcnt(0)" ::: "memory");
    __syncthreads();
    if (threadIdx.x == 0) {
        unsigned* bar = b.bar;
        __builtin_amdgcn_s_waitcnt(0);
        unsigned nloc = b.st[0], nx = b.st[1];
        if (nloc == 0u) { xcd_barrier_complete(bar, b.x, nloc, nx); b.st[0] = nloc; b.st[1] = nx; }
        const unsigned old = xb_add(&bar[XB_XSUB(b.x)], 1u);
        const unsigned gen = old / nloc;
        if (old + 1u == (gen + 1u) * nloc) {
            __builtin_amdgcn_fence(__ATOMIC_RELEASE, "agent");
            asm volatile("s_waitcnt vmcnt(0)" ::: "memory");
            const unsigned og = xb_add(&bar[XB_TOP], 1u);
            const unsigned tg = og / nx;
            if (og + 1u == (tg + 1u) * nx) xb_add(&bar[XB_TOPGEN], 1u);
            else XB_SPIN(xb_ld(&bar[XB_TOPGEN]) == tg, bar);
            __builtin_amdgcn_fence(__ATOMIC_ACQUIRE, "agent");
            xb_add(&bar[XB_XGEN(b.x)], 1u);
            asm volatile("s_waitcnt vmcnt(0)" ::: "memory");
        } else {
            XB_SPIN(xb_ld(&bar[XB_XGEN(b.x)]) == gen, bar);
            __builtin_amdgcn_fence(__ATOMIC_ACQUIRE, "agent");
            asm volatile("s_waitcnt vmcnt(0)" ::: "memory");
        }
    }
    __syncthreads();
}

constexpr int NPHASE = 21;
DEV void run_phase(const P& p, int l, int q, unsigned char* lds) {
    int bid = blockIdx.x, G = gridDim.x; asm volatile("" : "+s"(bid), "+s"(G));
    if (q == 0) {
        pg8::Gemm g{(const bf16_t*)(p.ws + WS_XB), (const bf16_t*)(p.ws + WS_WIN) + (size_t)l * INP * D, NTOK, INP, D};
        pg8::StaticOrder S; S.init(NTOK, INP, D, G, bid);
        pg8::EpiBf16 E{(bf16_t*)(p.ws + WS_U), INP};
        pg8::gemm_phase<pg8::EpiBf16, pg8::StaticOrder>((LAS unsigned char*)lds, g, S, E);
    } else if (q == 1) {
        for (int u = bid; u < 512; u += G) smp_mlstm(p, l, u, lds);
        for (int u = bid; u < 256; u += G) smp_ssd(p, l, u, lds);
        for (int u = bid; u < 512; u += G) mlstm_local(p, l, u, lds);
        for (int u = bid; u < 256; u += G) ssd_local(p, l, u, lds);
    } else if (q == 2) {
        for (int u = bid; u < 256; u += G) mlstm_scan(p, l, u, lds);
        for (int u = bid; u < 128; u += G) ssd_scan(p, l, u, lds);
        for (int u = bid; u < 132; u += G) convstate_copy(p, l, u);
    } else if (q == 3) {
        for (int u = bid; u < 512; u += G) mlstm_out(p, l, u, lds);
        for (int u = bid; u < 256; u += G) ssd_out(p, l, u, lds);
    } else if (q == 4) {
        pg8::Gemm g{(const bf16_t*)(p.ws + WS_MIXIN), (const bf16_t*)(p.ws + WS_WOUT) + (size_t)l * D * D, NTOK, D, D};
        pg8::EpiF32 E{(float*)(p.ws + WS_MIXF), D, (float*)(p.ws + WS_PART)};
        if (G == 256) { pg8::TailSplitOrder S; S.init(D, bid); pg8::gemm_phase<pg8::EpiF32, pg8::TailSplitOrder>((LAS unsigned char*)lds, g, S, E); }
        else { pg8::StaticOrder S; S.init(NTOK, D, D, G, bid); pg8::gemm_phase<pg8::EpiF32, pg8::StaticOrder>((LAS unsigned char*)lds, g, S, E); }
    } else if (q == 5) {
        phase_ln(p, l, 0);
    } else if (q == 6) {
        pg8::Gemm g{(const bf16_t*)(p.ws + WS_XB), (const bf16_t*)(p.ws + WS_WUP) + (size_t)l * DFF2 * D, NTOK, DFF2, D};
        pg8::StaticOrder S; S.init(NTOK, DFF2, D, G, bid);
        pg8::EpiBf16 E{(bf16_t*)(p.ws + WS_UP), DFF2};
        pg8::gemm_phase<pg8::EpiBf16, pg8::StaticOrder>((LAS unsigned char*)lds, g, S, E);
    } else if (q == 7) {
        phase_ffn_gate(p, l);
    } else if (q == 8) {
        pg8::Gemm g{(const bf16_t*)(p.ws + WS_ACT), (const bf16_t*)(p.ws + WS_WDN) + (size_t)l * D * DFF, NTOK, D, DFF};
        pg8::EpiF32 E{(float*)(p.ws + WS_MIXF), D, (float*)(p.ws + WS_PART)};
        if (G == 256) { pg8::TailSplitOrder S; S.init(DFF, bid); pg8::gemm_phase<pg8::EpiF32, pg8::TailSplitOrder>((LAS unsigned char*)lds, g, S, E); }
        else { pg8::StaticOrder S; S.init(NTOK, D, DFF, G, bid); pg8::gemm_phase<pg8::EpiF32, pg8::StaticOrder>((LAS unsigned char*)lds, g, S, E); }
    } else {
        phase_ln(p, l, 1);
    }
}
#if MK_MULTI
template <int Q> __global__ void __launch_bounds__(NTHR, 2) k_phase(P p) {
    extern __shared__ __attribute__((aligned(16))) unsigned char lds[];
    if (Q < 0) phase_prologue(p, lds); else run_phase(p, p.ph_lo, Q, lds);
}
#else
__global__ void __launch_bounds__(NTHR, 2) mk_fwd(P p) {
    extern __shared__ __attribute__((aligned(16))) unsigned char lds[];
    cg::grid_group grid = cg::this_grid();
    if (p.ph_hi < 0) grid.sync();
    if (threadIdx.x < 4) ((unsigned*)(lds + LDS_BYTES - 16))[threadIdx.x] = 0u;
    __syncthreads();
    (void)xcd_barrier_post((unsigned*)(p.ws + WS_BAR), (volatile LAS unsigned*)(lds + LDS_BYTES - 16));
#define GSYNC() do { XcdBarrier b_; b_.bar = (unsigned*)(p.ws + WS_BAR); b_.x = xb_xcc_id(); b_.st = (volatile LAS unsigned*)(lds + LDS_BYTES - 16); xcd_barrier(b_); } while (0)
    phase_prologue(p, lds);
#pragma unroll 1
    for (int l = 0; l < 2; ++l) {
        GSYNC(); run_phase(p, l, 0, lds);
        GSYNC(); run_phase(p, l, 1, lds);
        GSYNC(); run_phase(p, l, 2, lds);
        GSYNC(); run_phase(p, l, 3, lds);
        GSYNC(); run_phase(p, l, 4, lds);
        GSYNC(); run_phase(p, l, 5, lds);
        GSYNC(); run_phase(p, l, 6, lds);
        GSYNC(); run_phase(p, l, 7, lds);
        GSYNC(); run_phase(p, l, 8, lds);
        GSYNC(); run_phase(p, l, 9, lds);
    }
    for (int i = 0; i < PROBE_SYNCS; ++i) GSYNC();
}
#endif

extern "C" void kernel_launch(void* const* d_in, const int* in_sizes, int n_in, void* d_out, int out_size, void* d_ws, size_t ws_size, hipStream_t stream) {
    static int grid = 0;
    if (grid == 0) {
        if (n_in != 27 || ws_size < WS_END) { fprintf(stderr, "kernel_launch: unexpected n_in %d or ws_size %zu (need %zu)\n", n_in, ws_size, (size_t)WS_END); grid = -1; return; }
        int dev = 0, cus = 0, per_cu = 0;
        hipGetDevice(&dev);
        hipDeviceGetAttribute(&cus, hipDeviceAttributeMultiprocessorCount, dev);
#if MK_MULTI
        const void* fns[11] = {(const void*)k_phase<-1>, (const void*)k_phase<0>, (const void*)k_phase<1>, (const void*)k_phase<2>, (const void*)k_phase<3>, (const void*)k_phase<4>, (const void*)k_phase<5>,
                               (const void*)k_phase<6>, (const void*)k_phase<7>, (const void*)k_phase<8>, (const void*)k_phase<9>};
        for (int i = 0; i < 11; ++i) if (hipFuncSetAttribute(fns[i], hipFuncAttributeMaxDynamicSharedMemorySize, LDS_BYTES) != hipSuccess) { fprintf(stderr, "kernel_launch: hipFuncSetAttribute failed\n"); grid = -1; return; }
#else
        if (hipFuncSetAttribute((const void*)mk_fwd, hipFuncAttributeMaxDynamicSharedMemorySize, LDS_BYTES) != hipSuccess) { fprintf(stderr, "kernel_launch: hipFuncSetAttribute failed\n"); grid = -1; return; }
        hipOccupancyMaxActiveBlocksPerMultiprocessor(&per_cu, (const void*)mk_fwd, NTHR, LDS_BYTES);
        (void)hipGetLastError();
#endif
        (void)per_cu;
        grid = cus * 1;
    }
    if (grid < 0) return;
    P p{};
    const float** pp = (const float**)&p;
    for (int i = 0; i < 27; ++i) pp[i] = (const float*)d_in[i];
    p.out = (float*)d_out; p.ws = (unsigned char*)d_ws;
#if MK_MULTI
    p.ph_lo = 0; p.ph_hi = 0;
    if (PROBE_REP == -1) hipLaunchKernelGGL(k_phase<-1>, dim3(grid), dim3(NTHR), LDS_BYTES, stream, p);
    hipLaunchKernelGGL(k_phase<-1>, dim3(grid), dim3(NTHR), LDS_BYTES, stream, p);
    for (int l = 0; l < 2; ++l) {
        p.ph_lo = l;
        for (int rep = 0; rep < 1 + ((PROBE_REP == 0) || (PROBE_REP == 100 && (0 == 0 || 0 == 4 || 0 == 6 || 0 == 8))); ++rep) hipLaunchKernelGGL(k_phase<0>, dim3(grid), dim3(NTHR), LDS_BYTES, stream, p);
        for (int rep = 0; rep < 1 + ((PROBE_REP == 1) || (PROBE_REP == 100 && (1 == 0 || 1 == 4 || 1 == 6 || 1 == 8))); ++rep) hipLaunchKernelGGL(k_phase<1>, dim3(grid), dim3(NTHR), LDS_BYTES, stream, p);
        for (int rep = 0; rep < 1 + ((PROBE_REP == 2) || (PROBE_REP == 100 && (2 == 0 || 2 == 4 || 2 == 6 || 2 == 8))); ++rep) hipLaunchKernelGGL(k_phase<2>, dim3(grid), dim3(NTHR), LDS_BYTES, stream, p);
        for (int rep = 0; rep < 1 + ((PROBE_REP == 3) || (PROBE_REP == 100 && (3 == 0 || 3 == 4 || 3 == 6 || 3 == 8))); ++rep) hipLaunchKernelGGL(k_phase<3>, dim3(grid), dim3(NTHR), LDS_BYTES, stream, p);
        for (int rep = 0; rep < 1 + ((PROBE_REP == 4) || (PROBE_REP == 100 && (4 == 0 || 4 == 4 || 4 == 6 || 4 == 8))); ++rep) hipLaunchKernelGGL(k_phase<4>, dim3(grid), dim3(NTHR), LDS_BYTES, stream, p);
        for (int rep = 0; rep < 1 + ((PROBE_REP == 5) || (PROBE_REP == 100 && (5 == 0 || 5 == 4 || 5 == 6 || 5 == 8))); ++rep) hipLaunchKernelGGL(k_phase<5>, dim3(grid), dim3(NTHR), LDS_BYTES, stream, p);
        for (int rep = 0; rep < 1 + ((PROBE_REP == 6) || (PROBE_REP == 100 && (6 == 0 || 6 == 4 || 6 == 6 || 6 == 8))); ++rep) hipLaunchKernelGGL(k_phase<6>, dim3(grid), dim3(NTHR), LDS_BYTES, stream, p);
        for (int rep = 0; rep < 1 + ((PROBE_REP == 7) || (PROBE_REP == 100 && (7 == 0 || 7 == 4 || 7 == 6 || 7 == 8))); ++rep) hipLaunchKernelGGL(k_phase<7>, dim3(grid), dim3(NTHR), LDS_BYTES, stream, p);
        for (int rep = 0; rep < 1 + ((PROBE_REP == 8) || (PROBE_REP == 100 && (8 == 0 || 8 == 4 || 8 == 6 || 8 == 8))); ++rep) hipLaunchKernelGGL(k_phase<8>, dim3(grid), dim3(NTHR), LDS_BYTES, stream, p);
        for (int rep = 0; rep < 1 + ((PROBE_REP == 9) || (PROBE_REP == 100 && (9 == 0 || 9 == 4 || 9 == 6 || 9 == 8))); ++rep) hipLaunchKernelGGL(k_phase<9>, dim3(grid), dim3(NTHR), LDS_BYTES, stream, p);
    }
#else
    p.ph_lo = 0; p.ph_hi = NPHASE;
    if (hipMemsetAsync((char*)d_ws + WS_BAR, 0, 16384, stream) != hipSuccess) { fprintf(stderr, "kernel_launch: memset failed\n"); return; }
    void* args[] = {&p};
    hipError_t e = hipLaunchCooperativeKernel((const void*)mk_fwd, dim3(grid), dim3(NTHR), args, LDS_BYTES, stream);
    if (e != hipSuccess) fprintf(stderr, "cooperative launch failed: %s (grid %d)\n", hipGetErrorString(e), grid);
#endif
}
```

Measured before the change: 3.326 ms.

## Use LDS transpose reads, bf16 chunk buffers, batched nontemporal scans, interleaved phases

The mLSTM and SSD local kernels now store K/V row-major in LDS and build transposed MFMA fragments with ds_read_tr16, replacing per-element scalar transposed writes. Epilogues are reworked for vectorized packed stores. The mLSTM chunk-state buffer is stored in bf16 instead of fp32, halving its traffic at some precision cost. Scan and decode-state loops batch eight loads ahead and use nontemporal loads and stores. Phase 1 alternates the sample and local work order between odd and even blocks to balance load, and probe-only unit kernels are added for profiling.

```diff
diff --git a/kernel.hip b/kernel.hip
--- a/kernel.hip
+++ b/kernel.hip
@@ -104,6 +104,15 @@
     return v; }
 DEV f32x4 mfma16(bf16x8 a, bf16x8 b, f32x4 c) { return __builtin_amdgcn_mfma_f32_16x16x32_bf16(a, b, c, 0, 0, 0); }
 DEV void unpack8(uint4 x, float (&f)[8]) { f[0] = bflo(x.x); f[1] = bfhi(x.x); f[2] = bflo(x.y); f[3] = bfhi(x.y); f[4] = bflo(x.z); f[5] = bfhi(x.z); f[6] = bflo(x.w); f[7] = bfhi(x.w); }
+
+typedef short s16x4 __attribute__((ext_vector_type(4)));
+DEV bf16x8 tr_frag(const bf16_t* T, int pitch, int krow0, int col0, int lane) {
+    const int g = lane >> 4, q = (lane & 15) >> 2, pl = lane & 3;
+    const bf16_t* a0 = T + (krow0 + 8 * g + q) * pitch + col0 + 4 * pl;
+    const s16x4 lo = __builtin_amdgcn_ds_read_tr16_b64_v4i16((LAS s16x4*)a0);
+    const s16x4 hi = __builtin_amdgcn_ds_read_tr16_b64_v4i16((LAS s16x4*)(a0 + 4 * pitch));
+    return (bf16x8){lo[0], lo[1], lo[2], lo[3], hi[0], hi[1], hi[2], hi[3]};
+}
 
 namespace pg8 {
 constexpr int BM = 256, BK = 64, HALF = 128, HTB = HALF * BK * 2, STAGE_BYTES = 8 * HTB, NXCD = 8, WGM = 8;
@@ -317,8 +326,8 @@
     int tid_ = threadIdx.x; asm volatile("" : "+v"(tid_)); const int tid = tid_, lane = tid & 63, w = tid >> 6, fr = lane & 15, fq = lane >> 4;
     const bf16_t* U = (const bf16_t*)(p.ws + WS_U) + (size_t)(b * 2048 + c * 64) * INP;
     float* wsh = (float*)lds;
-    bf16_t* KWt = (bf16_t*)(lds + 1024);
-    bf16_t* Vt = KWt + 256 * 72;
+    bf16_t* KW = (bf16_t*)(lds + 1024);
+    bf16_t* V = KW + 64 * 272;
     float* gstat = (float*)(p.ws + WS_GSTAT);
     if (w == 0) {
         const float ig = bf2f(U[(size_t)lane * INP + UIG + h]) + p.b_i[l * 4 + h];
@@ -333,44 +342,40 @@
     __syncthreads();
 #pragma unroll
     for (int i = 0; i < 4; ++i) {
-        const int it = tid + 512 * i, s = it >> 5, d8 = (it & 31) * 8;
-        const uint4 kv = *(const uint4*)(U + (size_t)s * INP + UK + h * 256 + d8);
-        const uint4 vv = *(const uint4*)(U + (size_t)s * INP + UV + h * 256 + d8);
-        const float ws_ = wsh[s];
+        const int it = tid + 512 * i, s_ = it >> 5, d8 = (it & 31) * 8;
+        const uint4 kv = *(const uint4*)(U + (size_t)s_ * INP + UK + h * 256 + d8);
+        const uint4 vv = *(const uint4*)(U + (size_t)s_ * INP + UV + h * 256 + d8);
+        const float ws_ = wsh[s_];
         float kf[8]; unpack8(kv, kf);
-        const unsigned vw[4] = {vv.x, vv.y, vv.z, vv.w};
-#pragma unroll
-        for (int j = 0; j < 8; ++j) {
-            KWt[(d8 + j) * 72 + s] = f2bf(kf[j] * ws_);
-            Vt[(d8 + j) * 72 + s] = (bf16_t)((j & 1) ? (vw[j >> 1] >> 16) : (vw[j >> 1] & 0xffffu));
-        }
-    }
-    __syncthreads();
-    if (tid < 256) { float a = 0.f; for (int s = 0; s < 64; ++s) a += bf2f(KWt[tid * 72 + s]); ((float*)(p.ws + WS_NLOC))[(size_t)(bh * 32 + c) * 256 + tid] = a; }
+        u32x4 kw; kw.x = pk2(kf[0] * ws_, kf[1] * ws_); kw.y = pk2(kf[2] * ws_, kf[3] * ws_); kw.z = pk2(kf[4] * ws_, kf[5] * ws_); kw.w = pk2(kf[6] * ws_, kf[7] * ws_);
+        *(u32x4*)(KW + s_ * 272 + d8) = kw;
+        *(uint4*)(V + s_ * 272 + d8) = vv;
+    }
+    __syncthreads();
+    if (tid < 256) { float a = 0.f; for (int s_ = 0; s_ < 64; ++s_) a += bf2f(KW[s_ * 272 + tid]); ((float*)(p.ws + WS_NLOC))[(size_t)(bh * 32 + c) * 256 + tid] = a; }
     f32x4 acc[2][16];
 #pragma unroll
     for (int m = 0; m < 2; ++m)
 #pragma unroll
         for (int n = 0; n < 16; ++n) acc[m][n] = (f32x4){0.f, 0.f, 0.f, 0.f};
 #pragma unroll
-    for (int k0 = 0; k0 < 64; k0 += 32) {
-        bf16x8 a[2];
-#pragma unroll
-        for (int m = 0; m < 2; ++m) a[m] = *(const bf16x8*)(Vt + (32 * w + 16 * m + fr) * 72 + k0 + fq * 8);
+    for (int ks = 0; ks < 2; ++ks) {
+        bf16x8 vf[2];
+#pragma unroll
+        for (int m = 0; m < 2; ++m) vf[m] = tr_frag(V, 272, 32 * ks, 32 * w + 16 * m, lane);
 #pragma unroll
         for (int n = 0; n < 16; ++n) {
-            const bf16x8 bb = *(const bf16x8*)(KWt + (16 * n + fr) * 72 + k0 + fq * 8);
-#pragma unroll
-            for (int m = 0; m < 2; ++m) acc[m][n] = mfma16(a[m], bb, acc[m][n]);
-        }
-    }
-    float* Dp = (float*)(p.ws + WS_DBUF) + (size_t)(bh * 32 + c) * 65536;
+            const bf16x8 kf = tr_frag(KW, 272, 32 * ks, 16 * n, lane);
+#pragma unroll
+            for (int m = 0; m < 2; ++m) acc[m][n] = mfma16(kf, vf[m], acc[m][n]);
+        }
+    }
+    bf16_t* Dp = (bf16_t*)(p.ws + WS_DBUF) + (size_t)(bh * 32 + c) * 65536;
 #pragma unroll
     for (int m = 0; m < 2; ++m)
 #pragma unroll
-        for (int n = 0; n < 16; ++n)
-#pragma unroll
-            for (int j = 0; j < 4; ++j) Dp[(32 * w + 16 * m + fq * 4 + j) * 256 + 16 * n + fr] = acc[m][n][j];
+        for (int n = 0; n < 16; ++n) { u32x2 wv; wv.x = pk2(acc[m][n][0], acc[m][n][1]); wv.y = pk2(acc[m][n][2], acc[m][n][3]);
+            *(u32x2*)(Dp + (32 * w + 16 * m + fr) * 256 + 16 * n + fq * 4) = wv; }
     __syncthreads();
 }
 
@@ -393,15 +398,23 @@
     float run[8];
 #pragma unroll
     for (int i = 0; i < 8; ++i) run[i] = 0.f;
-    const float* Dp = (const float*)(p.ws + WS_DBUF) + (size_t)bh * 32 * 65536 + e0;
+    const bf16_t* Dp = (const bf16_t*)(p.ws + WS_DBUF) + (size_t)bh * 32 * 65536 + e0;
     bf16_t* Cp = (bf16_t*)(p.ws + WS_CT) + (size_t)bh * 32 * 65536 + e0;
-    for (int c = 0; c < 32; ++c) {
-        const f32x4 x0 = *(const f32x4*)(Dp + (size_t)c * 65536), x1 = *(const f32x4*)(Dp + (size_t)c * 65536 + 4);
-        const float a = fA[c], bq = fB[c];
-#pragma unroll
-        for (int i = 0; i < 4; ++i) { run[i] = a * run[i] + bq * x0[i]; run[4 + i] = a * run[4 + i] + bq * x1[i]; }
-        u32x4 wv; wv.x = pk2(run[0], run[1]); wv.y = pk2(run[2], run[3]); wv.z = pk2(run[4], run[5]); wv.w = pk2(run[6], run[7]);
-        *(u32x4*)(Cp + (size_t)c * 65536) = wv;
+#pragma unroll 1
+    for (int cb = 0; cb < 32; cb += 8) {
+        uint4 xx[8];
+#pragma unroll
+        for (int j = 0; j < 8; ++j) xx[j] = *(const uint4*)(Dp + (size_t)(cb + j) * 65536);
+#pragma unroll
+        for (int j = 0; j < 8; ++j) {
+            const int c = cb + j;
+            const float a = fA[c], bq = fB[c];
+            float xf[8]; unpack8(xx[j], xf);
+#pragma unroll
+            for (int i = 0; i < 8; ++i) run[i] = a * run[i] + bq * xf[i];
+            u32x4 wv; wv.x = pk2(run[0], run[1]); wv.y = pk2(run[2], run[3]); wv.z = pk2(run[4], run[5]); wv.w = pk2(run[6], run[7]);
+            *(u32x4*)(Cp + (size_t)c * 65536) = wv;
+        }
     }
     {
         float* o = p.out + O_PC + (size_t)(l * 16 + bh) * 65536;
@@ -430,13 +443,20 @@
     for (int i = 0; i < 8; ++i) run[i] = 0.f;
     const float* Sp = (const float*)(p.ws + WS_SBUF) + (size_t)bhd * 32 * 8192 + e0;
     bf16_t* Tp = (bf16_t*)(p.ws + WS_ST) + (size_t)bhd * 32 * 8192 + e0;
-    for (int c = 0; c < 32; ++c) {
-        const f32x4 x0 = *(const f32x4*)(Sp + (size_t)c * 8192), x1 = *(const f32x4*)(Sp + (size_t)c * 8192 + 4);
-        const float a = dec[c];
-#pragma unroll
-        for (int i = 0; i < 4; ++i) { run[i] = a * run[i] + x0[i]; run[4 + i] = a * run[4 + i] + x1[i]; }
-        u32x4 wv; wv.x = pk2(run[0], run[1]); wv.y = pk2(run[2], run[3]); wv.z = pk2(run[4], run[5]); wv.w = pk2(run[6], run[7]);
-        *(u32x4*)(Tp + (size_t)c * 8192) = wv;
+#pragma unroll 1
+    for (int cb = 0; cb < 32; cb += 8) {
+        f32x4 xx[8][2];
+#pragma unroll
+        for (int j = 0; j < 8; ++j) { xx[j][0] = __builtin_nontemporal_load((const f32x4*)(Sp + (size_t)(cb + j) * 8192)); xx[j][1] = __builtin_nontemporal_load((const f32x4*)(Sp + (size_t)(cb + j) * 8192 + 4)); }
+#pragma unroll
+        for (int j = 0; j < 8; ++j) {
+            const int c = cb + j;
+            const float a = dec[c];
+#pragma unroll
+            for (int i = 0; i < 4; ++i) { run[i] = a * run[i] + xx[j][0][i]; run[4 + i] = a * run[4 + i] + xx[j][1][i]; }
+            u32x4 wv; wv.x = pk2(run[0], run[1]); wv.y = pk2(run[2], run[3]); wv.z = pk2(run[4], run[5]); wv.w = pk2(run[6], run[7]);
+            *(u32x4*)(Tp + (size_t)c * 8192) = wv;
+        }
     }
     float* o = p.out + O_PS + (size_t)(l * 64 + bhd) * 8192 + e0;
     *(f32x4*)o = (f32x4){run[0], run[1], run[2], run[3]}; *(f32x4*)(o + 4) = (f32x4){run[4], run[5], run[6], run[7]};
@@ -459,8 +479,8 @@
     const bf16_t* U = (const bf16_t*)(p.ws + WS_U) + (size_t)r0 * INP;
     bf16_t* Qs = (bf16_t*)lds;
     bf16_t* Ks = Qs + 64 * 264;
-    bf16_t* Vt = Ks + 64 * 264;
-    bf16_t* Ss = Vt + 256 * 72;
+    bf16_t* V = Ks + 64 * 264;
+    bf16_t* Ss = V + 64 * 272;
     float* fl = (float*)(lds + 113664);
     float* bsh = fl; float* ash = fl + 64; float* mth = fl + 128; float* wint = fl + 192; float* rdn = fl + 256; float* qn = fl + 320; float* nprev = fl + 384; float* red = fl + 640;
     float* stat = fl + 1152;
@@ -477,13 +497,10 @@
     if (tid >= 256) { const int d = tid - 256; nprev[d] = c > 0 ? ((const float*)(p.ws + WS_NST))[(size_t)(bh * 32 + c - 1) * 256 + d] : 0.f; }
 #pragma unroll
     for (int i = 0; i < 4; ++i) {
-        const int it = tid + 512 * i, s = it >> 5, d8 = (it & 31) * 8;
-        *(uint4*)(Qs + s * 264 + d8) = *(const uint4*)(U + (size_t)s * INP + UQ + h * 256 + d8);
-        *(uint4*)(Ks + s * 264 + d8) = *(const uint4*)(U + (size_t)s * INP + UK + h * 256 + d8);
-        const uint4 vv = *(const uint4*)(U + (size_t)s * INP + UV + h * 256 + d8);
-        const unsigned vw[4] = {vv.x, vv.y, vv.z, vv.w};
-#pragma unroll
-        for (int j = 0; j < 8; ++j) Vt[(d8 + j) * 72 + s] = (bf16_t)((j & 1) ? (vw[j >> 1] >> 16) : (vw[j >> 1] & 0xffffu));
+        const int it = tid + 512 * i, s_ = it >> 5, d8 = (it & 31) * 8;
+        *(uint4*)(Qs + s_ * 264 + d8) = *(const uint4*)(U + (size_t)s_ * INP + UQ + h * 256 + d8);
+        *(uint4*)(Ks + s_ * 264 + d8) = *(const uint4*)(U + (size_t)s_ * INP + UK + h * 256 + d8);
+        *(uint4*)(V + s_ * 272 + d8) = *(const uint4*)(U + (size_t)s_ * INP + UV + h * 256 + d8);
     }
     __syncthreads();
     {
@@ -499,9 +516,9 @@
         for (int n = 0; n < 2; ++n)
 #pragma unroll
             for (int j = 0; j < 4; ++j) {
-                const int t = 16 * mt_ + fq * 4 + j, s = 16 * (nt0 + n) + fr;
-                const float val = (s <= t) ? sacc[n][j] * expf(bsh[t] - mth[t] + ash[s]) : 0.f;
-                Ss[t * 72 + s] = f2bf(val);
+                const int t = 16 * mt_ + fq * 4 + j, s_ = 16 * (nt0 + n) + fr;
+                const float val = (s_ <= t) ? sacc[n][j] * expf(bsh[t] - mth[t] + ash[s_]) : 0.f;
+                Ss[t * 72 + s_] = f2bf(val);
             }
         const int t = tid >> 3, part = tid & 7;
         float a = 0.f;
@@ -512,7 +529,7 @@
     __syncthreads();
     if (tid < 64) {
         float di = 0.f;
-        for (int s = 0; s < 64; ++s) di += bf2f(Ss[tid * 72 + s]);
+        for (int s_ = 0; s_ < 64; ++s_) di += bf2f(Ss[tid * 72 + s_]);
         const float den = di + wint[tid] * qn[tid];
         rdn[tid] = 1.0f / fmaxf(fabsf(den), expf(-mth[tid]));
     }
@@ -523,14 +540,14 @@
 #pragma unroll
         for (int n = 0; n < 2; ++n) { acc1[m][n] = (f32x4){0.f, 0.f, 0.f, 0.f}; acc2[m][n] = (f32x4){0.f, 0.f, 0.f, 0.f}; }
 #pragma unroll
-    for (int k0 = 0; k0 < 64; k0 += 32) {
-        bf16x8 a[4];
-#pragma unroll
-        for (int m = 0; m < 4; ++m) a[m] = *(const bf16x8*)(Ss + (16 * m + fr) * 72 + k0 + fq * 8);
-#pragma unroll
-        for (int n = 0; n < 2; ++n) { const bf16x8 bb = *(const bf16x8*)(Vt + (e0 + 16 * n + fr) * 72 + k0 + fq * 8);
-#pragma unroll
-            for (int m = 0; m < 4; ++m) acc1[m][n] = mfma16(a[m], bb, acc1[m][n]); }
+    for (int ks = 0; ks < 2; ++ks) {
+        bf16x8 sf[4];
+#pragma unroll
+        for (int m = 0; m < 4; ++m) sf[m] = *(const bf16x8*)(Ss + (16 * m + fr) * 72 + 32 * ks + fq * 8);
+#pragma unroll
+        for (int n = 0; n < 2; ++n) { const bf16x8 vf = tr_frag(V, 272, 32 * ks, e0 + 16 * n, lane);
+#pragma unroll
+            for (int m = 0; m < 4; ++m) acc1[m][n] = mfma16(vf, sf[m], acc1[m][n]); }
     }
     if (c > 0) {
         const bf16_t* CTp = (const bf16_t*)(p.ws + WS_CT) + (size_t)(bh * 32 + c - 1) * 65536;
@@ -540,62 +557,64 @@
 #pragma unroll
             for (int m = 0; m < 4; ++m) a[m] = *(const bf16x8*)(Qs + (16 * m + fr) * 264 + k0 + fq * 8);
 #pragma unroll
-            for (int n = 0; n < 2; ++n) { const bf16x8 bb = *(const bf16x8*)(CTp + (size_t)(e0 + 16 * n + fr) * 256 + k0 + fq * 8);
-#pragma unroll
-                for (int m = 0; m < 4; ++m) acc2[m][n] = mfma16(a[m], bb, acc2[m][n]); }
-        }
-    }
-    __syncthreads();
-#pragma unroll
-    for (int m = 0; m < 4; ++m)
-#pragma unroll
-        for (int j = 0; j < 4; ++j) {
-            const int t = 16 * m + fq * 4 + j;
-            const float wi = wint[t], rd = rdn[t];
-            float s = 0.f;
-#pragma unroll
-            for (int n = 0; n < 2; ++n) { const float hv = (acc1[m][n][j] + wi * acc2[m][n][j]) * rd; acc1[m][n][j] = hv; s += hv; }
-            s += __shfl_xor(s, 1); s += __shfl_xor(s, 2); s += __shfl_xor(s, 4); s += __shfl_xor(s, 8);
-            if (fr == 0) red[t * 8 + w] = s;
-        }
-    __syncthreads();
-    if (tid < 64) { float s = 0.f;
-#pragma unroll
-        for (int i = 0; i < 8; ++i) s += red[tid * 8 + i];
-        stat[tid] = s * (1.0f / 256.0f); }
-    __syncthreads();
-#pragma unroll
-    for (int m = 0; m < 4; ++m)
-#pragma unroll
-        for (int j = 0; j < 4; ++j) {
-            const int t = 16 * m + fq * 4 + j;
-            const float mu = stat[t];
-            float s = 0.f;
-#pragma unroll
-            for (int n = 0; n < 2; ++n) { const float dv = acc1[m][n][j] - mu; acc1[m][n][j] = dv; s += dv * dv; }
-            s += __shfl_xor(s, 1); s += __shfl_xor(s, 2); s += __shfl_xor(s, 4); s += __shfl_xor(s, 8);
-            if (fr == 0) red[t * 8 + w] = s;
-        }
-    __syncthreads();
-    if (tid < 64) { float s = 0.f;
-#pragma unroll
-        for (int i = 0; i < 8; ++i) s += red[tid * 8 + i];
-        stat[64 + tid] = rsqrtf(s * (1.0f / 256.0f) + 1e-6f); }
+            for (int n = 0; n < 2; ++n) { const bf16x8 cf = *(const bf16x8*)(CTp + (size_t)(e0 + 16 * n + fr) * 256 + k0 + fq * 8);
+#pragma unroll
+                for (int m = 0; m < 4; ++m) acc2[m][n] = mfma16(cf, a[m], acc2[m][n]); }
+        }
+    }
+    __syncthreads();
+#pragma unroll
+    for (int m = 0; m < 4; ++m) {
+        const int t = 16 * m + fr;
+        const float wi = wint[t], rd = rdn[t];
+        float sm = 0.f;
+#pragma unroll
+        for (int n = 0; n < 2; ++n)
+#pragma unroll
+            for (int j = 0; j < 4; ++j) { const float hv = (acc1[m][n][j] + wi * acc2[m][n][j]) * rd; acc1[m][n][j] = hv; sm += hv; }
+        sm += __shfl_xor(sm, 16); sm += __shfl_xor(sm, 32);
+        if (fq == 0) red[t * 8 + w] = sm;
+    }
+    __syncthreads();
+    if (tid < 64) { float sm = 0.f;
+#pragma unroll
+        for (int i = 0; i < 8; ++i) sm += red[tid * 8 + i];
+        stat[tid] = sm * (1.0f / 256.0f); }
+    __syncthreads();
+#pragma unroll
+    for (int m = 0; m < 4; ++m) {
+        const int t = 16 * m + fr;
+        const float mu = stat[t];
+        float sm = 0.f;
+#pragma unroll
+        for (int n = 0; n < 2; ++n)
+#pragma unroll
+            for (int j = 0; j < 4; ++j) { const float dv = acc1[m][n][j] - mu; acc1[m][n][j] = dv; sm += dv * dv; }
+        sm += __shfl_xor(sm, 16); sm += __shfl_xor(sm, 32);
+        if (fq == 0) red[t * 8 + w] = sm;
+    }
+    __syncthreads();
+    if (tid < 64) { float sm = 0.f;
+#pragma unroll
+        for (int i = 0; i < 8; ++i) sm += red[tid * 8 + i];
+        stat[64 + tid] = rsqrtf(sm * (1.0f / 256.0f) + 1e-6f); }
     __syncthreads();
     bf16_t* MX = (bf16_t*)(p.ws + WS_MIXIN);
 #pragma unroll
-    for (int m = 0; m < 4; ++m)
-#pragma unroll
-        for (int j = 0; j < 4; ++j) {
-            const int t = 16 * m + fq * 4 + j;
-            const float rs = stat[64 + t];
-#pragma unroll
-            for (int n = 0; n < 2; ++n) {
-                const int e = e0 + 16 * n + fr;
-                const float o = bf2f(U[(size_t)t * INP + UO + h * 256 + e]);
-                MX[(size_t)(r0 + t) * D + h * 256 + e] = f2bf(acc1[m][n][j] * rs * p.m_norm_w[l * 1024 + h * 256 + e] * sigmoidf_(o));
-            }
-        }
+    for (int m = 0; m < 4; ++m) {
+        const int t = 16 * m + fr;
+        const float rs = stat[64 + t];
+#pragma unroll
+        for (int n = 0; n < 2; ++n) {
+            const int e4 = e0 + 16 * n + fq * 4;
+            const uint2 ov = *(const uint2*)(U + (size_t)t * INP + UO + h * 256 + e4);
+            const f32x4 nw = *(const f32x4*)(p.m_norm_w + l * 1024 + h * 256 + e4);
+            u32x2 wv;
+            wv.x = pk2(acc1[m][n][0] * rs * nw[0] * sigmoidf_(bflo(ov.x)), acc1[m][n][1] * rs * nw[1] * sigmoidf_(bfhi(ov.x)));
+            wv.y = pk2(acc1[m][n][2] * rs * nw[2] * sigmoidf_(bflo(ov.y)), acc1[m][n][3] * rs * nw[3] * sigmoidf_(bfhi(ov.y)));
+            *(u32x2*)(MX + (size_t)(r0 + t) * D + h * 256 + e4) = wv;
+        }
+    }
     __syncthreads();
 }
 
@@ -622,9 +641,9 @@
     int tid_ = threadIdx.x; asm volatile("" : "+v"(tid_)); const int tid = tid_, lane = tid & 63, w = tid >> 6, fr = lane & 15, fq = lane >> 4;
     const int r0 = b * 2048 + c * 64;
     const bf16_t* U = (const bf16_t*)(p.ws + WS_U) + (size_t)r0 * INP;
-    bf16_t* XWt = (bf16_t*)lds;
-    bf16_t* BmT = XWt + 512 * 72;
-    float* wsh = (float*)(lds + 92160);
+    bf16_t* XW = (bf16_t*)lds;
+    bf16_t* Bmn = XW + 64 * 528;
+    float* wsh = (float*)(lds + 86016);
     {
         const int head = g * 8 + w;
         const float dt = softplusf_(bf2f(U[(size_t)lane * INP + UDT + head]) + p.dt_bias[l * 16 + head]);
@@ -637,17 +656,15 @@
     __syncthreads();
     const float* cw = p.s_conv_w + (size_t)l * 4 * 1536; const float* cb = p.s_conv_b + (size_t)l * 1536;
     for (int i = 0; i < 10; ++i) {
-        const int it = tid + 512 * i, tlo = it & 7, gsub = (it >> 3) & 7, blk = it >> 6, tb = blk & 7, gb = blk >> 3;
-        const int t = tb * 8 + tlo, gidx = gb * 8 + gsub;
+        const int it = tid + 512 * i, t = it / 80, gidx = it % 80;
         const int ch8 = gidx < 64 ? g * 512 + gidx * 8 : 1024 + g * 128 + (gidx - 64) * 8;
         float v[8];
         ssd_conv8(U + (size_t)t * INP, c * 64 + t, cw, cb, ch8, v);
         if (gidx < 64) { const float sc = wsh[(gidx >> 3) * 64 + t];
-#pragma unroll
-            for (int k = 0; k < 8; ++k) XWt[(gidx * 8 + k) * 72 + t] = f2bf(v[k] * sc); }
-        else {
-#pragma unroll
-            for (int k = 0; k < 8; ++k) BmT[((gidx - 64) * 8 + k) * 72 + t] = f2bf(v[k]); }
+            u32x4 wv; wv.x = pk2(v[0] * sc, v[1] * sc); wv.y = pk2(v[2] * sc, v[3] * sc); wv.z = pk2(v[4] * sc, v[5] * sc); wv.w = pk2(v[6] * sc, v[7] * sc);
+            *(u32x4*)(XW + t * 528 + gidx * 8) = wv; }
+        else { u32x4 wv; wv.x = pk2(v[0], v[1]); wv.y = pk2(v[2], v[3]); wv.z = pk2(v[4], v[5]); wv.w = pk2(v[6], v[7]);
+            *(u32x4*)(Bmn + t * 144 + (gidx - 64) * 8) = wv; }
     }
     __syncthreads();
     f32x4 acc[4][8];
@@ -656,22 +673,20 @@
 #pragma unroll
         for (int n = 0; n < 8; ++n) acc[m][n] = (f32x4){0.f, 0.f, 0.f, 0.f};
 #pragma unroll
-    for (int k0 = 0; k0 < 64; k0 += 32) {
-        bf16x8 a[4];
-#pragma unroll
-        for (int m = 0; m < 4; ++m) a[m] = *(const bf16x8*)(XWt + (64 * w + 16 * m + fr) * 72 + k0 + fq * 8);
-#pragma unroll
-        for (int n = 0; n < 8; ++n) { const bf16x8 bb = *(const bf16x8*)(BmT + (16 * n + fr) * 72 + k0 + fq * 8);
-#pragma unroll
-            for (int m = 0; m < 4; ++m) acc[m][n] = mfma16(a[m], bb, acc[m][n]); }
+    for (int ks = 0; ks < 2; ++ks) {
+        bf16x8 xf[4];
+#pragma unroll
+        for (int m = 0; m < 4; ++m) xf[m] = tr_frag(XW, 528, 32 * ks, 64 * w + 16 * m, lane);
+#pragma unroll
+        for (int n = 0; n < 8; ++n) { const bf16x8 bf_ = tr_frag(Bmn, 144, 32 * ks, 16 * n, lane);
+#pragma unroll
+            for (int m = 0; m < 4; ++m) acc[m][n] = mfma16(bf_, xf[m], acc[m][n]); }
     }
     float* Sp = (float*)(p.ws + WS_SBUF) + (size_t)((b * 16 + g * 8 + w) * 32 + c) * 8192;
 #pragma unroll
     for (int m = 0; m < 4; ++m)
 #pragma unroll
-        for (int n = 0; n < 8; ++n)
-#pragma unroll
-            for (int j = 0; j < 4; ++j) Sp[(16 * m + fq * 4 + j) * 128 + 16 * n + fr] = acc[m][n][j];
+        for (int n = 0; n < 8; ++n) *(f32x4*)(Sp + (16 * m + fr) * 128 + 16 * n + fq * 4) = acc[m][n];
     __syncthreads();
 }
 
@@ -680,11 +695,11 @@
     int tid_ = threadIdx.x; asm volatile("" : "+v"(tid_)); const int tid = tid_, lane = tid & 63, w = tid >> 6, fr = lane & 15, fq = lane >> 4;
     const int r0 = b * 2048 + c * 64;
     const bf16_t* U = (const bf16_t*)(p.ws + WS_U) + (size_t)r0 * INP;
-    bf16_t* XsT = (bf16_t*)lds;
-    bf16_t* Bm = XsT + 512 * 72;
+    bf16_t* Xs = (bf16_t*)lds;
+    bf16_t* Bm = Xs + 64 * 528;
     bf16_t* Cm = Bm + 64 * 136;
-    float* CB = (float*)(lds + 108544);
-    float* bsh = (float*)(lds + 125952);
+    float* CB = (float*)(lds + 102400);
+    float* bsh = (float*)(lds + 119808);
     float* dtsh = bsh + 512;
     float* red = dtsh + 512;
     float* stat = red + 512;
@@ -697,17 +712,14 @@
     }
     const float* cw = p.s_conv_w + (size_t)l * 4 * 1536; const float* cb = p.s_conv_b + (size_t)l * 1536;
     for (int i = 0; i < 12; ++i) {
-        const int it = tid + 512 * i, tlo = it & 7, gsub = (it >> 3) & 7, blk = it >> 6, tb = blk & 7, gb = blk >> 3;
-        const int t = tb * 8 + tlo, gidx = gb * 8 + gsub;
+        const int it = tid + 512 * i, t = it / 96, gidx = it % 96;
         const int ch8 = gidx < 64 ? g * 512 + gidx * 8 : (gidx < 80 ? 1024 + g * 128 + (gidx - 64) * 8 : 1280 + g * 128 + (gidx - 80) * 8);
         float v[8];
         ssd_conv8(U + (size_t)t * INP, c * 64 + t, cw, cb, ch8, v);
-        if (gidx < 64) {
-#pragma unroll
-            for (int k = 0; k < 8; ++k) XsT[(gidx * 8 + k) * 72 + t] = f2bf(v[k]); }
-        else {
-            u32x4 wv; wv.x = pk2(v[0], v[1]); wv.y = pk2(v[2], v[3]); wv.z = pk2(v[4], v[5]); wv.w = pk2(v[6], v[7]);
-            if (gidx < 80) *(u32x4*)(Bm + t * 136 + (gidx - 64) * 8) = wv; else *(u32x4*)(Cm + t * 136 + (gidx - 80) * 8) = wv; }
+        u32x4 wv; wv.x = pk2(v[0], v[1]); wv.y = pk2(v[2], v[3]); wv.z = pk2(v[4], v[5]); wv.w = pk2(v[6], v[7]);
+        if (gidx < 64) *(u32x4*)(Xs + t * 528 + gidx * 8) = wv;
+        else if (gidx < 80) *(u32x4*)(Bm + t * 136 + (gidx - 64) * 8) = wv;
+        else *(u32x4*)(Cm + t * 136 + (gidx - 80) * 8) = wv;
     }
     __syncthreads();
     {
@@ -731,22 +743,26 @@
 #pragma unroll
         for (int n = 0; n < 4; ++n) { acc1[m][n] = (f32x4){0.f, 0.f, 0.f, 0.f}; acc2[m][n] = (f32x4){0.f, 0.f, 0.f, 0.f}; }
 #pragma unroll
-    for (int m = 0; m < 4; ++m)
-#pragma unroll
-        for (int ks = 0; ks < 2; ++ks) {
+    for (int ks = 0; ks < 2; ++ks) {
+        bf16x8 xf[4];
+#pragma unroll
+        for (int n = 0; n < 4; ++n) xf[n] = tr_frag(Xs, 528, 32 * ks, 64 * w + 16 * n, lane);
+#pragma unroll
+        for (int m = 0; m < 4; ++m) {
             if (ks * 32 > 16 * m + 15) continue;
             const int t = 16 * m + fr, s0 = 32 * ks + fq * 8;
             const float bt = bsh[w * 64 + t];
             const f32x4 c0 = *(const f32x4*)(CB + t * 68 + s0), c1 = *(const f32x4*)(CB + t * 68 + s0 + 4);
             float mv[8];
 #pragma unroll
-            for (int i = 0; i < 8; ++i) { const int s = s0 + i; const float cv = i < 4 ? c0[i & 3] : c1[i & 3];
-                mv[i] = (s <= t) ? cv * expf(bt - bsh[w * 64 + s]) * dtsh[w * 64 + s] : 0.f; }
+            for (int i = 0; i < 8; ++i) { const int s_ = s0 + i; const float cv = i < 4 ? c0[i & 3] : c1[i & 3];
+                mv[i] = (s_ <= t) ? cv * expf(bt - bsh[w * 64 + s_]) * dtsh[w * 64 + s_] : 0.f; }
             union { u32x4 u; bf16x8 v; } af;
             af.u.x = pk2(mv[0], mv[1]); af.u.y = pk2(mv[2], mv[3]); af.u.z = pk2(mv[4], mv[5]); af.u.w = pk2(mv[6], mv[7]);
 #pragma unroll
-            for (int n = 0; n < 4; ++n) { const bf16x8 bb = *(const bf16x8*)(XsT + (64 * w + 16 * n + fr) * 72 + 32 * ks + fq * 8); acc1[m][n] = mfma16(af.v, bb, acc1[m][n]); }
-        }
+            for (int n = 0; n < 4; ++n) acc1[m][n] = mfma16(xf[n], af.v, acc1[m][n]);
+        }
+    }
     if (c > 0) {
         const bf16_t* STp = (const bf16_t*)(p.ws + WS_ST) + (size_t)((b * 16 + head) * 32 + c - 1) * 8192;
 #pragma unroll
@@ -755,49 +771,53 @@
 #pragma unroll
             for (int m = 0; m < 4; ++m) a[m] = *(const bf16x8*)(Cm + (16 * m + fr) * 136 + k0 + fq * 8);
 #pragma unroll
-            for (int n = 0; n < 4; ++n) { const bf16x8 bb = *(const bf16x8*)(STp + (16 * n + fr) * 128 + k0 + fq * 8);
-#pragma unroll
-                for (int m = 0; m < 4; ++m) acc2[m][n] = mfma16(a[m], bb, acc2[m][n]); }
+            for (int n = 0; n < 4; ++n) { const bf16x8 sf = *(const bf16x8*)(STp + (16 * n + fr) * 128 + k0 + fq * 8);
+#pragma unroll
+                for (int m = 0; m < 4; ++m) acc2[m][n] = mfma16(sf, a[m], acc2[m][n]); }
         }
     }
     const float dsk = p.D_skip[l * 16 + head];
 #pragma unroll
-    for (int m = 0; m < 4; ++m)
-#pragma unroll
-        for (int j = 0; j < 4; ++j) {
-            const int t = 16 * m + fq * 4 + j;
-            const float eb = expf(bsh[w * 64 + t]);
-            float s = 0.f;
-#pragma unroll
-            for (int n = 0; n < 4; ++n) {
-                const int pp = 16 * n + fr;
-                const float y = acc1[m][n][j] + eb * acc2[m][n][j] + dsk * bf2f(XsT[(64 * w + pp) * 72 + t]);
-                const float z = bf2f(U[(size_t)t * INP + UZ + g * 512 + w * 64 + pp]);
-                const float gt = y * siluf_(z);
-                acc1[m][n][j] = gt; s += gt * gt;
+    for (int m = 0; m < 4; ++m) {
+        const int t = 16 * m + fr;
+        const float eb = expf(bsh[w * 64 + t]);
+        float sm = 0.f;
+#pragma unroll
+        for (int n = 0; n < 4; ++n) {
+            const int pp4 = 16 * n + fq * 4;
+            const uint2 xv = *(const uint2*)(Xs + t * 528 + 64 * w + pp4);
+            const uint2 zv = *(const uint2*)(U + (size_t)t * INP + UZ + g * 512 + w * 64 + pp4);
+            const float xs4[4] = {bflo(xv.x), bfhi(xv.x), bflo(xv.y), bfhi(xv.y)};
+            const float z4[4] = {bflo(zv.x), bfhi(zv.x), bflo(zv.y), bfhi(zv.y)};
+#pragma unroll
+            for (int j = 0; j < 4; ++j) {
+                const float y = acc1[m][n][j] + eb * acc2[m][n][j] + dsk * xs4[j];
+                const float gt = y * z4[j] * sigmoidf_(z4[j]);
+                acc1[m][n][j] = gt; sm += gt * gt;
             }
-            s += __shfl_xor(s, 1); s += __shfl_xor(s, 2); s += __shfl_xor(s, 4); s += __shfl_xor(s, 8);
-            if (fr == 0) red[t * 8 + w] = s;
-        }
-    __syncthreads();
-    if (tid < 64) { float s = 0.f;
-#pragma unroll
-        for (int i = 0; i < 8; ++i) s += red[tid * 8 + i];
-        stat[tid] = rsqrtf(s * (1.0f / 512.0f) + 1e-6f); }
+        }
+        sm += __shfl_xor(sm, 16); sm += __shfl_xor(sm, 32);
+        if (fq == 0) red[t * 8 + w] = sm;
+    }
+    __syncthreads();
+    if (tid < 64) { float sm = 0.f;
+#pragma unroll
+        for (int i = 0; i < 8; ++i) sm += red[tid * 8 + i];
+        stat[tid] = rsqrtf(sm * (1.0f / 512.0f) + 1e-6f); }
     __syncthreads();
     bf16_t* MX = (bf16_t*)(p.ws + WS_MIXIN);
 #pragma unroll
-    for (int m = 0; m < 4; ++m)
-#pragma unroll
-        for (int j = 0; j < 4; ++j) {
-            const int t = 16 * m + fq * 4 + j;
-            const float rs = stat[t];
-#pragma unroll
-            for (int n = 0; n < 4; ++n) {
-                const int ch = g * 512 + w * 64 + 16 * n + fr;
-                MX[(size_t)(r0 + t) * D + 1024 + ch] = f2bf(acc1[m][n][j] * rs * p.s_norm_w[l * 1024 + ch]);
-            }
-        }
+    for (int m = 0; m < 4; ++m) {
+        const int t = 16 * m + fr;
+        const float rs = stat[t];
+#pragma unroll
+        for (int n = 0; n < 4; ++n) {
+            const int ch = g * 512 + w * 64 + 16 * n + fq * 4;
+            const f32x4 nw = *(const f32x4*)(p.s_norm_w + l * 1024 + ch);
+            u32x2 wv; wv.x = pk2(acc1[m][n][0] * rs * nw[0], acc1[m][n][1] * rs * nw[1]); wv.y = pk2(acc1[m][n][2] * rs * nw[2], acc1[m][n][3] * rs * nw[3]);
+            *(u32x2*)(MX + (size_t)(r0 + t) * D + 1024 + ch) = wv;
+        }
+    }
     __syncthreads();
 }
 
@@ -857,15 +877,20 @@
 #pragma unroll
     for (int t = 0; t < 8; ++t) { num[t] = (f32x4){0.f, 0.f, 0.f, 0.f}; vv[t] = *(const f32x4*)(vn + t * 256 + e4); }
     const float decay = sc[24];
-#pragma unroll 4
-    for (int i = 0; i < 32; ++i) {
-        const int d = w + 8 * i;
-        const f32x4 cc = *(const f32x4*)(C0 + (size_t)d * 256 + e4);
-        const f32x4 q0 = *(const f32x4*)(qT + d * 8), q1 = *(const f32x4*)(qT + d * 8 + 4), k0 = *(const f32x4*)(kwT + d * 8), k1 = *(const f32x4*)(kwT + d * 8 + 4);
-        f32x4 cn = cc * decay;
-#pragma unroll
-        for (int t = 0; t < 4; ++t) { num[t] += cc * q0[t]; num[4 + t] += cc * q1[t]; cn += vv[t] * k0[t]; cn += vv[4 + t] * k1[t]; }
-        *(f32x4*)(Cout + (size_t)d * 256 + e4) = cn;
+#pragma unroll 1
+    for (int ib = 0; ib < 4; ++ib) {
+        f32x4 cc[8];
+#pragma unroll
+        for (int j = 0; j < 8; ++j) cc[j] = __builtin_nontemporal_load((const f32x4*)(C0 + (size_t)(w + 8 * (ib * 8 + j)) * 256 + e4));
+#pragma unroll
+        for (int j = 0; j < 8; ++j) {
+            const int d = w + 8 * (ib * 8 + j);
+            const f32x4 q0 = *(const f32x4*)(qT + d * 8), q1 = *(const f32x4*)(qT + d * 8 + 4), k0 = *(const f32x4*)(kwT + d * 8), k1 = *(const f32x4*)(kwT + d * 8 + 4);
+            f32x4 cn = cc[j] * decay;
+#pragma unroll
+            for (int t = 0; t < 4; ++t) { num[t] += cc[j] * q0[t]; num[4 + t] += cc[j] * q1[t]; cn += vv[t] * k0[t]; cn += vv[4 + t] * k1[t]; }
+            __builtin_nontemporal_store(cn, (f32x4*)(Cout + (size_t)d * 256 + e4));
+        }
     }
 #pragma unroll
     for (int t = 0; t < 8; ++t) *(f32x4*)(red + (w * 8 + t) * 256 + e4) = num[t];
@@ -973,10 +998,13 @@
         acc[nt] = (f32x4){0.f, 0.f, 0.f, 0.f};
         const int pp = 16 * nt + fr;
         const f32x4 xw0 = *(const f32x4*)(xwT + (64 * w + pp) * 8), xw1 = *(const f32x4*)(xwT + (64 * w + pp) * 8 + 4);
-#pragma unroll 1
+        f32x4 sv[4][2];
+#pragma unroll
+        for (int ks = 0; ks < 4; ++ks) { sv[ks][0] = __builtin_nontemporal_load((const f32x4*)(S0 + pp * 128 + 32 * ks + fq * 8)); sv[ks][1] = __builtin_nontemporal_load((const f32x4*)(S0 + pp * 128 + 32 * ks + fq * 8 + 4)); }
+#pragma unroll
         for (int ks = 0; ks < 4; ++ks) {
             const int n0 = 32 * ks + fq * 8;
-            const f32x4 s0 = *(const f32x4*)(S0 + pp * 128 + n0), s1 = *(const f32x4*)(S0 + pp * 128 + n0 + 4);
+            const f32x4 s0 = sv[ks][0], s1 = sv[ks][1];
             union { u32x4 u; bf16x8 v; } bfr;
             bfr.u.x = pk2(s0[0], s0[1]); bfr.u.y = pk2(s0[2], s0[3]); bfr.u.z = pk2(s1[0], s1[1]); bfr.u.w = pk2(s1[2], s1[3]);
             const bf16x8 af = *(const bf16x8*)(Cmb + fr * 136 + n0);
@@ -988,8 +1016,9 @@
                 const f32x4 bm0 = *(const f32x4*)(Bmf + s * 128 + n0), bm1 = *(const f32x4*)(Bmf + s * 128 + n0 + 4);
                 o0 += bm0 * xv; o1 += bm1 * xv;
             }
-            *(f32x4*)(So + pp * 128 + n0) = o0; *(f32x4*)(So + pp * 128 + n0 + 4) = o1;
-        }
+            __builtin_nontemporal_store(o0, (f32x4*)(So + pp * 128 + n0)); __builtin_nontemporal_store(o1, (f32x4*)(So + pp * 128 + n0 + 4));
+        }
+        asm volatile("" ::: "memory");
     }
     const float dsk = p.D_skip[l * 16 + head];
     float gts[4][4];
@@ -1193,10 +1222,17 @@
         pg8::EpiBf16 E{(bf16_t*)(p.ws + WS_U), INP};
         pg8::gemm_phase<pg8::EpiBf16, pg8::StaticOrder>((LAS unsigned char*)lds, g, S, E);
     } else if (q == 1) {
-        for (int u = bid; u < 512; u += G) smp_mlstm(p, l, u, lds);
-        for (int u = bid; u < 256; u += G) smp_ssd(p, l, u, lds);
-        for (int u = bid; u < 512; u += G) mlstm_local(p, l, u, lds);
-        for (int u = bid; u < 256; u += G) ssd_local(p, l, u, lds);
+        const int par = bid & 1;
+#pragma unroll 1
+        for (int half = 0; half < 2; ++half) {
+            if ((half ^ par) == 0) {
+                for (int u = bid; u < 512; u += G) smp_mlstm(p, l, u, lds);
+                for (int u = bid; u < 256; u += G) smp_ssd(p, l, u, lds);
+            } else {
+                for (int u = bid; u < 512; u += G) mlstm_local(p, l, u, lds);
+                for (int u = bid; u < 256; u += G) ssd_local(p, l, u, lds);
+            }
+        }
     } else if (q == 2) {
         for (int u = bid; u < 256; u += G) mlstm_scan(p, l, u, lds);
         for (int u = bid; u < 128; u += G) ssd_scan(p, l, u, lds);
@@ -1228,6 +1264,18 @@
     }
 }
 #if MK_MULTI
+template <int T> __global__ void __launch_bounds__(NTHR, 2) k_unit(P p) {
+    extern __shared__ __attribute__((aligned(16))) unsigned char lds[];
+    const int l = p.ph_lo; int bid = blockIdx.x, G = gridDim.x;
+    if (T == 11) for (int u = bid; u < 512; u += G) smp_mlstm(p, l, u, lds);
+    if (T == 12) for (int u = bid; u < 256; u += G) smp_ssd(p, l, u, lds);
+    if (T == 13) for (int u = bid; u < 512; u += G) mlstm_local(p, l, u, lds);
+    if (T == 14) for (int u = bid; u < 256; u += G) ssd_local(p, l, u, lds);
+    if (T == 31) for (int u = bid; u < 512; u += G) mlstm_out(p, l, u, lds);
+    if (T == 32) for (int u = bid; u < 256; u += G) ssd_out(p, l, u, lds);
+    if (T == 21) for (int u = bid; u < 256; u += G) mlstm_scan(p, l, u, lds);
+    if (T == 22) for (int u = bid; u < 128; u += G) ssd_scan(p, l, u, lds);
+}
 template <int Q> __global__ void __launch_bounds__(NTHR, 2) k_phase(P p) {
     extern __shared__ __attribute__((aligned(16))) unsigned char lds[];
     if (Q < 0) phase_prologue(p, lds); else run_phase(p, p.ph_lo, Q, lds);
@@ -1293,6 +1341,10 @@
         for (int rep = 0; rep < 1 + ((PROBE_REP == 1) || (PROBE_REP == 100 && (1 == 0 || 1 == 4 || 1 == 6 || 1 == 8))); ++rep) hipLaunchKernelGGL(k_phase<1>, dim3(grid), dim3(NTHR), LDS_BYTES, stream, p);
         for (int rep = 0; rep < 1 + ((PROBE_REP == 2) || (PROBE_REP == 100 && (2 == 0 || 2 == 4 || 2 == 6 || 2 == 8))); ++rep) hipLaunchKernelGGL(k_phase<2>, dim3(grid), dim3(NTHR), LDS_BYTES, stream, p);
         for (int rep = 0; rep < 1 + ((PROBE_REP == 3) || (PROBE_REP == 100 && (3 == 0 || 3 == 4 || 3 == 6 || 3 == 8))); ++rep) hipLaunchKernelGGL(k_phase<3>, dim3(grid), dim3(NTHR), LDS_BYTES, stream, p);
+        if (PROBE_REP == 11 || PROBE_REP == 12 || PROBE_REP == 13 || PROBE_REP == 14 || PROBE_REP == 31 || PROBE_REP == 32 || PROBE_REP == 21 || PROBE_REP == 22) {
+            hipFuncSetAttribute((const void*)k_unit<PROBE_REP>, hipFuncAttributeMaxDynamicSharedMemorySize, LDS_BYTES);
+            hipLaunchKernelGGL(k_unit<PROBE_REP>, dim3(grid), dim3(NTHR), LDS_BYTES, stream, p);
+        }
         for (int rep = 0; rep < 1 + ((PROBE_REP == 4) || (PROBE_REP == 100 && (4 == 0 || 4 == 4 || 4 == 6 || 4 == 8))); ++rep) hipLaunchKernelGGL(k_phase<4>, dim3(grid), dim3(NTHR), LDS_BYTES, stream, p);
         for (int rep = 0; rep < 1 + ((PROBE_REP == 5) || (PROBE_REP == 100 && (5 == 0 || 5 == 4 || 5 == 6 || 5 == 8))); ++rep) hipLaunchKernelGGL(k_phase<5>, dim3(grid), dim3(NTHR), LDS_BYTES, stream, p);
         for (int rep = 0; rep < 1 + ((PROBE_REP == 6) || (PROBE_REP == 100 && (6 == 0 || 6 == 4 || 6 == 6 || 6 == 8))); ++rep) hipLaunchKernelGGL(k_phase<6>, dim3(grid), dim3(NTHR), LDS_BYTES, stream, p);
```

After: 3.158 ms. -5.0%, faster.
